# Kernel tuning notes

Hardware: AMD Instinct MI355X
Metric: run time of the kernel (lower is better)

Reference implementation:

```python
"""Hybrid bidirectional encoder block (Hymba-style parallel head groups), one layer,
applied with the same parameters to two request groups.

Inputs:
  x_prompt (BATCH, SEQ, D_MODEL), x_sample (DEC_BATCH, DEC_SEQ, D_MODEL)
  c_prompt (BATCH, D_MODEL),      c_sample (DEC_BATCH, D_MODEL)  conditioning vectors
  per-layer weights with a leading DEPTH axis.
Outputs: (y_prompt (BATCH, SEQ, D_MODEL), y_sample (DEC_BATCH, DEC_SEQ, D_MODEL)).

Layer:  adaLN(c) -> 6 modulation vectors (shift/scale/gate for two sub-layers)
  h = RMSNorm(x)*(1+scale1)+shift1
  [q|k|v|u] = h @ w_in                      (one combined input projection)
  head group A: 2-D neighbourhood attention over the 64-wide token grid with
                QK-norm and a learned per-head 2-D relative position bias
  head group B: multi-scale centred mean pooling (2,4,8,16) minus identity,
                per-group linear map, per-channel scale
  x = x + gate1 * (concat(A, B) @ w_out)
  h = RMSNorm(x)*(1+scale2)+shift2
  x = x + gate2 * ( silu(dwconv3(h@w_up)_gate) * dwconv3(h@w_up)_val ) @ w_down
"""
import jax, jax.numpy as jnp
from jax import lax

D_MODEL = 1024
BATCH = 8
SEQ = 2048
DEPTH = 1
DEC_BATCH = 2
DEC_SEQ = 8192

GRID_W = 64
MIX_WIDTH = D_MODEL
ATT_WIDTH = MIX_WIDTH // 2
HEAD_DIM = 64
N_HEADS = ATT_WIDTH // HEAD_DIM
POOL_WIDTH = MIX_WIDTH - ATT_WIDTH
POOL_WINDOWS = (2, 4, 8, 16)
N_POOL = len(POOL_WINDOWS)
POOL_GROUP_DIM = POOL_WIDTH // N_POOL
IN_WIDTH = 3 * ATT_WIDTH + POOL_WIDTH
WIN_ROWS = 8
WIN_COLS = 16
D_FF = 2816
CONV_W = 3
EPS = 1e-6


def rmsnorm(x, g):
    xf = x.astype(jnp.float32)
    y = xf * lax.rsqrt(jnp.mean(xf * xf, axis=-1, keepdims=True) + EPS)
    return (y * g.astype(jnp.float32)).astype(x.dtype)


def neighborhood_attention(q, k, v, rpb):
    B, T, H, hd = q.shape
    rows = T // GRID_W
    kh = min(WIN_ROWS, rows)
    kw = WIN_COLS
    qg = q.reshape(B, rows, GRID_W, H, hd)
    kg = k.reshape(B, rows, GRID_W, H, hd)
    vg = v.reshape(B, rows, GRID_W, H, hd)
    cols = jnp.arange(GRID_W)
    col_start = jnp.clip(cols - kw // 2, 0, GRID_W - kw)
    col_idx = col_start[:, None] + jnp.arange(kw)[None, :]
    dc = col_idx - cols[:, None] + (WIN_COLS - 1)
    scale = HEAD_DIM ** -0.5

    def row_block(r):
        rs = jnp.clip(r - kh // 2, 0, rows - kh)
        q_r = lax.dynamic_index_in_dim(qg, r, axis=1, keepdims=False)
        k_rows = lax.dynamic_slice_in_dim(kg, rs, kh, axis=1)
        v_rows = lax.dynamic_slice_in_dim(vg, rs, kh, axis=1)
        k_nb = k_rows[:, :, col_idx]
        v_nb = v_rows[:, :, col_idx]
        s = jnp.einsum('bqhd,biqjhd->bhqij', q_r, k_nb)
        dr = rs + jnp.arange(kh) - r + (WIN_ROWS - 1)
        bias = rpb[:, dr[None, :, None], dc[:, None, :]]
        s = s.astype(jnp.float32) * scale + bias.astype(jnp.float32)[None]
        p = jax.nn.softmax(s.reshape(B, H, GRID_W, kh * kw), axis=-1)
        p = p.reshape(B, H, GRID_W, kh, kw).astype(v.dtype)
        return jnp.einsum('bhqij,biqjhd->bqhd', p, v_nb)

    out = lax.map(row_block, jnp.arange(rows))
    return jnp.transpose(out, (1, 0, 2, 3, 4)).reshape(B, T, H * hd)


def multiscale_pool(u, w_pool, pool_scale):
    B, T, _ = u.shape
    ug = u.reshape(B, T, N_POOL, POOL_GROUP_DIM).astype(jnp.float32)
    cs = jnp.concatenate([jnp.zeros((B, 1, N_POOL, POOL_GROUP_DIM), jnp.float32),
                          jnp.cumsum(ug, axis=1)], axis=1)
    t = jnp.arange(T)
    means = []
    for g, w in enumerate(POOL_WINDOWS):
        lo = jnp.clip(t - w // 2, 0, T)
        hi = jnp.clip(t - w // 2 + w, 0, T)
        cnt = (hi - lo).astype(jnp.float32)
        means.append((cs[:, hi, g] - cs[:, lo, g]) / cnt[None, :, None])
    mixed = (jnp.stack(means, axis=2) - ug).astype(u.dtype)
    y = jnp.einsum('btgc,gcd->btgd', mixed, w_pool)
    return y.reshape(B, T, POOL_WIDTH) * pool_scale


def dwconv3(x, w, b):
    xp = jnp.pad(x, ((0, 0), (1, 1), (0, 0)))
    return xp[:, :-2] * w[0] + xp[:, 1:-1] * w[1] + xp[:, 2:] * w[2] + b


def encoder_layer(x, c, w_ada, b_ada, norm1_g, norm2_g, w_in, q_norm_g, k_norm_g,
                  rpb, w_pool, pool_scale, w_out, w_up, conv_w, conv_b, w_down):
    B, T, D = x.shape
    mod = jnp.einsum('bd,de->be', jax.nn.silu(c), w_ada) + b_ada
    sh1, sc1, g1, sh2, sc2, g2 = jnp.split(mod[:, None, :], 6, axis=-1)

    h = rmsnorm(x, norm1_g) * (1 + sc1) + sh1
    proj = jnp.einsum('btd,de->bte', h, w_in)
    q, k, v, u = jnp.split(proj, [ATT_WIDTH, 2 * ATT_WIDTH, 3 * ATT_WIDTH], axis=-1)
    q = rmsnorm(q.reshape(B, T, N_HEADS, HEAD_DIM), q_norm_g)
    k = rmsnorm(k.reshape(B, T, N_HEADS, HEAD_DIM), k_norm_g)
    v = v.reshape(B, T, N_HEADS, HEAD_DIM)
    a = neighborhood_attention(q, k, v, rpb)
    p = multiscale_pool(u, w_pool, pool_scale)
    mixed = jnp.einsum('bte,ed->btd', jnp.concatenate([a, p], axis=-1), w_out)
    x = x + g1 * mixed

    h = rmsnorm(x, norm2_g) * (1 + sc2) + sh2
    up = dwconv3(jnp.einsum('btd,df->btf', h, w_up), conv_w, conv_b)
    gate, val = jnp.split(up, 2, axis=-1)
    y = jnp.einsum('btf,fd->btd', jax.nn.silu(gate) * val, w_down)
    return x + g2 * y


def setup_inputs(seed: int = 0) -> dict:
    key = jax.random.key(seed)
    ks = jax.random.split(key, 24)
    nrm = jax.random.normal
    L, D, F = DEPTH, D_MODEL, D_FF
    f32 = jnp.float32
    conv_center = jnp.zeros((CONV_W, 1), f32).at[CONV_W // 2].set(1.0)
    return {
        "x_prompt": nrm(ks[0], (BATCH, SEQ, D), f32),
        "x_sample": nrm(ks[1], (DEC_BATCH, DEC_SEQ, D), f32),
        "c_prompt": nrm(ks[2], (BATCH, D), f32),
        "c_sample": nrm(ks[3], (DEC_BATCH, D), f32),
        "w_ada": nrm(ks[4], (L, D, 6 * D), f32) * (0.5 * D ** -0.5),
        "b_ada": nrm(ks[5], (L, 6 * D), f32) * 0.02,
        "norm1_g": 1.0 + 0.05 * nrm(ks[6], (L, D), f32),
        "norm2_g": 1.0 + 0.05 * nrm(ks[7], (L, D), f32),
        "w_in": nrm(ks[8], (L, D, IN_WIDTH), f32) * D ** -0.5,
        "q_norm_g": 1.0 + 0.05 * nrm(ks[9], (L, HEAD_DIM), f32),
        "k_norm_g": 1.0 + 0.05 * nrm(ks[10], (L, HEAD_DIM), f32),
        "rpb": 0.5 * nrm(ks[11], (L, N_HEADS, 2 * WIN_ROWS - 1, 2 * WIN_COLS - 1), f32),
        "w_pool": nrm(ks[12], (L, N_POOL, POOL_GROUP_DIM, POOL_GROUP_DIM), f32) * POOL_GROUP_DIM ** -0.5,
        "pool_scale": 1.0 + 0.1 * nrm(ks[13], (L, POOL_WIDTH), f32),
        "w_out": nrm(ks[14], (L, MIX_WIDTH, D), f32) * MIX_WIDTH ** -0.5,
        "w_up": nrm(ks[15], (L, D, 2 * F), f32) * D ** -0.5,
        "conv_w": conv_center[None] + 0.2 * nrm(ks[16], (L, CONV_W, 2 * F), f32),
        "conv_b": 0.02 * nrm(ks[17], (L, 2 * F), f32),
        "w_down": nrm(ks[18], (L, F, D), f32) * F ** -0.5,
    }


def reference(x_prompt, x_sample, c_prompt, c_sample, w_ada, b_ada, norm1_g, norm2_g,
              w_in, q_norm_g, k_norm_g, rpb, w_pool, pool_scale, w_out, w_up,
              conv_w, conv_b, w_down):
    y_prompt = x_prompt
    y_sample = x_sample
    for l in range(DEPTH):
        params = (w_ada[l], b_ada[l], norm1_g[l], norm2_g[l], w_in[l], q_norm_g[l],
                  k_norm_g[l], rpb[l], w_pool[l], pool_scale[l], w_out[l], w_up[l],
                  conv_w[l], conv_b[l], w_down[l])
        y_prompt = encoder_layer(y_prompt, c_prompt, *params)
        y_sample = encoder_layer(y_sample, c_sample, *params)
    return (y_prompt, y_sample)
```

## Files before the change

### kernel.hip

```cpp
#include <hip/hip_runtime.h>
#include <cstdio>
#include <cstdint>

constexpr int D = 1024, MT = 32768, NPR = 16384, INW = 2048, ATTW = 512, HD = 64, NH = 8, FF = 2816, FF2 = 5632, NBATCH = 10, MODW = 6144;
constexpr float EPS = 1e-6f;

namespace pg8 {
#define PG8_LAS __attribute__((address_space(3)))
typedef unsigned short bf16_t;
typedef short bf16x8 __attribute__((ext_vector_type(8)));
typedef float f32x4 __attribute__((ext_vector_type(4)));
typedef unsigned u32x4 __attribute__((ext_vector_type(4)));
constexpr int BM = 256, BK = 64, HALF = 128, HTB = HALF * BK * 2  , STAGE_BYTES = 8 * HTB, NXCD = 8, WGM = 8;

__host__ __device__ __forceinline__ int lds_byte(int r, int c) { const int st = (r >> 4) * 2 + (c >> 5), rr = r & 15, cc = c & 31, ob = rr * 64 + cc * 2; return st * 1024 + (ob ^ (((ob >> 9) & 1) << 5)); }
__host__ __device__ __forceinline__ void stage_rc(int b, int& R, int& C) { const int st = b / 1024, sb = b % 1024, swz = sb ^ (((sb >> 9) & 1) << 5); R = (st >> 1) * 16 + swz / 64; C = (st & 1) * 32 + (swz % 64) / 2; }
__host__ __device__ __forceinline__ int perm32(int rho) { const int n = rho >> 4, i = rho & 15; return 8 * (i >> 2) + 4 * n + (i & 3); }

struct Unit { int pm, pn; };
struct Gemm { const bf16_t* A; const bf16_t* Bt; int M, N, K; };

struct StaticOrder {
    int nM, nN, nwg, G, c;
    __host__ __device__ void init(int M, int N, int G_, int c_) { nM = M / BM; nN = N / BM; nwg = nM * nN; G = G_; c = c_; }
    __host__ __device__ bool next(int i, Unit& u) const {
        const long L = (long)i * G + c; if (L >= nwg) return false;
        int wgid = (int)L; { const int q = nwg / NXCD, r = nwg % NXCD, xcd = wgid % NXCD, off = wgid / NXCD; wgid = (xcd < r ? xcd * (q + 1) : r * (q + 1) + (xcd - r) * q) + off; }
        const int nig = WGM * nN, gid = wgid / nig, fm = gid * WGM, gsz = (nM - fm) < WGM ? (nM - fm) : WGM;
        u.pm = fm + ((wgid % nig) % gsz); u.pn = (wgid % nig) / gsz; return true;
    }
    __device__ __forceinline__ void a_ready(const Unit&) const {}
    __device__ __forceinline__ void done(const Unit&) const {}
};

template <class Epi, class Sched, bool ALIGN_EPI = false, bool SP2 = false>
__device__ __forceinline__ void gemm_phase(PG8_LAS unsigned char* lds, const Gemm g, const Sched& S, const Epi& E) {
    const int tid = threadIdx.x, wid = __builtin_amdgcn_readfirstlane(tid >> 6), lane = tid & 63, wr = wid >> 2, wc = wid & 3, fr = lane & 15, fq = lane >> 4;
    const int K = g.K, nt = K / BK;
    unsigned voffA[2], voffB[2];
#pragma unroll
    for (int i = 0; i < 2; ++i) { int R, C; stage_rc(tid * 16 + i * 8192, R, C); const int Rb = Epi::PERM ? ((R & ~31) + perm32(R & 31)) : R;
        const int Ra = Epi::PERMA ? ((R & 64) + 4 * (R & 15) + ((R >> 4) & 3)) : R;
        voffA[i] = (unsigned)(Ra * K + C) * 2u; voffB[i] = (unsigned)(Rb * K + C) * 2u; }
    const size_t kstep = (size_t)(BK * 2);
    const size_t hstep = (size_t)HALF * K * 2;
    const size_t tstep = 2 * hstep;
    const unsigned ldsw = (unsigned)wid * 1024u;
    const int aoff = lds_byte(wr * 64 + fr, fq * 8), boff = lds_byte(wc * 32 + fr, fq * 8);
#define PG8_SA(b, h) (((b) * 2 + (h)) * HTB)
#define PG8_SB(b, h) ((4 + (b) * 2 + (h)) * HTB)
#define PG8_STAGE(bufoff, gbase, voff) do { _Pragma("unroll") for (int _i = 0; _i < 2; ++_i) \
        __builtin_amdgcn_global_load_lds((const unsigned*)((const char*)(gbase) + (voff)[_i]), (PG8_LAS unsigned*)(lds + (bufoff) + ldsw + _i * 8192), 16, 0, 0); } while (0)
#define PG8_LDA(dst, b, h) do { _Pragma("unroll") for (int m = 0; m < 4; ++m) _Pragma("unroll") for (int k = 0; k < 2; ++k) dst[m][k] = *(const PG8_LAS bf16x8*)(lds + PG8_SA(b, h) + aoff + m * 2048 + k * 1024); } while (0)
#define PG8_LDB(dst, b, h) do { _Pragma("unroll") for (int n = 0; n < 2; ++n) _Pragma("unroll") for (int k = 0; k < 2; ++k) dst[n][k] = *(const PG8_LAS bf16x8*)(lds + PG8_SB(b, h) + boff + n * 2048 + k * 1024); } while (0)
#define PG8_MMA(ai, bj, At, Bt) do { __builtin_amdgcn_s_setprio(1); _Pragma("unroll") for (int m = 0; m < 4; ++m) _Pragma("unroll") for (int n = 0; n < 2; ++n) _Pragma("unroll") for (int k = 0; k < 2; ++k) \
        acc[ai][bj][m][n] = __builtin_amdgcn_mfma_f32_16x16x32_bf16(Bt[n][k], At[m][k], acc[ai][bj][m][n], 0, 0, 0); __builtin_amdgcn_s_setprio(0); } while (0)
#define PG8_WAIT_V(n) asm volatile("s_waitcnt vmcnt(" #n ")" ::: "memory")
#define PG8_WAIT_L(n) asm volatile("s_waitcnt lgkmcnt(" #n ")" ::: "memory")
#define PG8_BAR __builtin_amdgcn_s_barrier()
#define PG8_SCHED __builtin_amdgcn_sched_barrier(0)
    Unit cur, nxt; int ui = 0;
    if (!S.next(0, cur)) return;
    f32x4 acc[2][2][4][2];
#pragma unroll
    for (int a = 0; a < 2; ++a)
#pragma unroll
        for (int b = 0; b < 2; ++b)
#pragma unroll
            for (int m = 0; m < 4; ++m)
#pragma unroll
                for (int n = 0; n < 2; ++n) acc[a][b][m][n] = (f32x4){0.f, 0.f, 0.f, 0.f};
    bf16x8 At[4][2], B0[2][2], B1[2][2];
    const char* cA = (const char*)g.A + (size_t)cur.pm * tstep; const char* cB = (const char*)g.Bt + (size_t)cur.pn * tstep;
    S.a_ready(cur);
    if constexpr (SP2) {
        PG8_STAGE(PG8_SB(0, 0), cB, voffB); PG8_STAGE(PG8_SB(0, 1), cB + hstep, voffB); PG8_STAGE(PG8_SA(0, 0), cA, voffA); PG8_STAGE(PG8_SA(0, 1), cA + hstep, voffA);
        if (wr == 1) PG8_BAR;
        PG8_WAIT_V(2); PG8_BAR;
        PG8_STAGE(PG8_SB(1, 0), cB + kstep, voffB); PG8_STAGE(PG8_SA(1, 0), cA + kstep, voffA); PG8_STAGE(PG8_SB(1, 1), cB + hstep + kstep, voffB);
        PG8_WAIT_V(6); PG8_BAR;
    } else {
        PG8_STAGE(PG8_SB(0, 0), cB, voffB); PG8_STAGE(PG8_SA(0, 0), cA, voffA); PG8_STAGE(PG8_SB(0, 1), cB + hstep, voffB); PG8_STAGE(PG8_SA(0, 1), cA + hstep, voffA);
        if (wr == 1) PG8_BAR;
        PG8_WAIT_V(4); PG8_BAR;
        PG8_STAGE(PG8_SB(1, 0), cB + kstep, voffB); PG8_STAGE(PG8_SA(1, 0), cA + kstep, voffA); PG8_STAGE(PG8_SB(1, 1), cB + hstep + kstep, voffB);
        PG8_WAIT_V(6); PG8_BAR;
    }
    for (;;) {
        const bool has_next = S.next(ui + 1, nxt);
        const char* nA = has_next ? (const char*)g.A + (size_t)nxt.pm * tstep : cA; const char* nB = has_next ? (const char*)g.Bt + (size_t)nxt.pn * tstep : cB;
        for (int t = 0; t < nt; t += 2) {
            const bool last = (t == nt - 2);
            const char* a1 = cA + (size_t)(t + 1) * kstep;
            const char* a2 = last ? nA : cA + (size_t)(t + 2) * kstep; const char* b2 = last ? nB : cB + (size_t)(t + 2) * kstep;
            const char* a3 = a2 + kstep; const char* b3 = b2 + kstep;
            if (last && has_next) S.a_ready(nxt);
            if constexpr (SP2) {
            PG8_LDB(B0, 0, 0); PG8_LDB(B1, 0, 1); PG8_SCHED; PG8_LDA(At, 0, 0); PG8_STAGE(PG8_SA(1, 1), a1 + hstep, voffA);
            PG8_WAIT_V(8); PG8_WAIT_L(0); PG8_BAR; PG8_MMA(0, 0, At, B0); PG8_MMA(0, 1, At, B1); PG8_BAR; PG8_SCHED;
            PG8_LDA(At, 0, 1); PG8_STAGE(PG8_SB(0, 0), b2, voffB); PG8_STAGE(PG8_SB(0, 1), b2 + hstep, voffB); PG8_STAGE(PG8_SA(0, 0), a2, voffA);
            PG8_WAIT_V(8); PG8_WAIT_L(0); PG8_BAR; PG8_MMA(1, 0, At, B0); PG8_MMA(1, 1, At, B1); PG8_BAR; PG8_SCHED;
            PG8_LDB(B0, 1, 0); PG8_LDB(B1, 1, 1); PG8_SCHED; PG8_LDA(At, 1, 0); PG8_STAGE(PG8_SA(0, 1), a2 + hstep, voffA);
            PG8_WAIT_V(8); PG8_WAIT_L(0); PG8_BAR; PG8_MMA(0, 0, At, B0); PG8_MMA(0, 1, At, B1); PG8_BAR; PG8_SCHED;
            PG8_LDA(At, 1, 1); PG8_STAGE(PG8_SB(1, 0), b3, voffB); PG8_STAGE(PG8_SB(1, 1), b3 + hstep, voffB); PG8_STAGE(PG8_SA(1, 0), a3, voffA);
            PG8_WAIT_V(8); PG8_WAIT_L(0); PG8_BAR; PG8_MMA(1, 0, At, B0); PG8_MMA(1, 1, At, B1); PG8_BAR; PG8_SCHED;
            } else {
            PG8_LDB(B0, 0, 0); PG8_SCHED; PG8_LDA(At, 0, 0); PG8_STAGE(PG8_SA(1, 1), a1 + hstep, voffA);
            PG8_WAIT_L(8); PG8_BAR; PG8_WAIT_L(0); PG8_MMA(0, 0, At, B0); PG8_BAR; PG8_SCHED;
            PG8_LDB(B1, 0, 1); PG8_STAGE(PG8_SB(0, 0), b2, voffB);
            PG8_BAR; PG8_WAIT_L(0); PG8_MMA(0, 1, At, B1); PG8_BAR;
            PG8_LDA(At, 0, 1); PG8_STAGE(PG8_SA(0, 0), a2, voffA);
            PG8_BAR; PG8_WAIT_L(0); PG8_MMA(1, 0, At, B0); PG8_BAR; PG8_SCHED;
            PG8_STAGE(PG8_SB(0, 1), b2 + hstep, voffB);
            PG8_WAIT_V(6); PG8_BAR; PG8_MMA(1, 1, At, B1); PG8_BAR;
            PG8_LDB(B0, 1, 0); PG8_SCHED; PG8_LDA(At, 1, 0); PG8_STAGE(PG8_SA(0, 1), a2 + hstep, voffA);
            PG8_WAIT_L(8); PG8_BAR; PG8_WAIT_L(0); PG8_MMA(0, 0, At, B0); PG8_BAR; PG8_SCHED;
            PG8_LDB(B1, 1, 1); PG8_STAGE(PG8_SB(1, 0), b3, voffB);
            PG8_BAR; PG8_WAIT_L(0); PG8_MMA(0, 1, At, B1); PG8_BAR;
            PG8_LDA(At, 1, 1); PG8_STAGE(PG8_SA(1, 0), a3, voffA);
            PG8_BAR; PG8_WAIT_L(0); PG8_MMA(1, 0, At, B0); PG8_BAR; PG8_SCHED;
            PG8_STAGE(PG8_SB(1, 1), b3 + hstep, voffB);
            PG8_WAIT_V(6); PG8_BAR; PG8_MMA(1, 1, At, B1); PG8_BAR;
            }
        }
        if constexpr (ALIGN_EPI) { if (wr == 0) PG8_BAR; }
        if constexpr (!Epi::AFTER_DRAIN) { E(acc, cur, wr, wc, fr, fq); S.done(cur); }
        if (!has_next) break;
#pragma unroll
        for (int a = 0; a < 2; ++a)
#pragma unroll
            for (int b = 0; b < 2; ++b)
#pragma unroll
                for (int m = 0; m < 4; ++m)
#pragma unroll
                    for (int n = 0; n < 2; ++n) acc[a][b][m][n] = (f32x4){0.f, 0.f, 0.f, 0.f};
        cur = nxt; cA = nA; cB = nB; ++ui;
        if constexpr (ALIGN_EPI) { if (wr == 1) PG8_BAR; }
    }
    PG8_WAIT_V(0);
    if constexpr (!ALIGN_EPI) { if (wr == 0) PG8_BAR; }
    PG8_BAR;
    if constexpr (Epi::AFTER_DRAIN) { E.fused(acc, cur, wr, wc, fr, fq, lds, wid, lane); S.done(cur); }
#undef PG8_SA
#undef PG8_SB
#undef PG8_STAGE
#undef PG8_LDA
#undef PG8_LDB
#undef PG8_MMA
#undef PG8_WAIT_V
#undef PG8_WAIT_L
#undef PG8_BAR
#undef PG8_SCHED
}
}
#ifndef PG8_SP2
#define PG8_SP2 true
#endif
#ifndef PG8_ALIGN
#define PG8_ALIGN true
#endif
constexpr size_t MiB = 1u << 20;
constexpr size_t WS_CTL = 0, CTL_ZERO_BYTES = 3 * MiB;
constexpr size_t OFF_MOD = 65536, OFF_C2 = 327680, OFF_RSS2 = 589824, OFF_HSS = 1 * MiB;
constexpr size_t WS_WUP = 3 * MiB, WS_WDN = 3 * MiB, WS_SMALL = 14 * MiB, WS_H1 = 16 * MiB, WS_MIXB = 16 * MiB, WS_ACT = 80 * MiB, WS_CAT = 80 * MiB, WS_WIN = 144 * MiB, WS_WOUT = 148 * MiB;
constexpr size_t DO_PROJ = 0, DO_XG2 = 0, DO_EDGE = 64 * MiB;
constexpr size_t WS_END = 256 * MiB;
constexpr int CW_BAR = 4096;
constexpr int RING_OFF = 0, RING_BYTES = 131072, LDSCTL_OFF = RING_BYTES, MISC_OFF = LDSCTL_OFF + 320, LDS_BYTES = 147456;
constexpr int NWAVES = 8;
constexpr int XCH_OFF = LDSCTL_OFF + 1024;
constexpr int BIAS_OFF = LDSCTL_OFF + 1024, RK_OFF = LDSCTL_OFF + 4096;

#define GAS __attribute__((address_space(1)))
#define LAS __attribute__((address_space(3)))
typedef unsigned short bf16;
typedef unsigned v4u __attribute__((ext_vector_type(4)));
typedef unsigned v2u __attribute__((ext_vector_type(2)));
using pg8::f32x4;
#define LDS_WAIT() asm volatile("s_waitcnt lgkmcnt(0)" ::: "memory")
#define VM_WAIT() asm volatile("s_waitcnt vmcnt(0)" ::: "memory")
__device__ __forceinline__ unsigned f2bf(float f) { unsigned u = __builtin_bit_cast(unsigned, f); return (u + 0x7fffu + ((u >> 16) & 1u)) >> 16; }
__device__ __forceinline__ unsigned pk2(float lo, float hi) { return f2bf(lo) | (f2bf(hi) << 16); }
__device__ __forceinline__ float bflo(unsigned w) { return __builtin_bit_cast(float, w << 16); }
__device__ __forceinline__ float bfhi(unsigned w) { return __builtin_bit_cast(float, w & 0xffff0000u); }
__device__ __forceinline__ unsigned cvt_pk(float lo, float hi) { unsigned r; asm volatile("v_cvt_pk_bf16_f32 %0, %1, %2" : "=v"(r) : "v"(lo), "v"(hi)); return r; }
__device__ __forceinline__ int batch_of_row(int row) { return row < NPR ? (row >> 11) : 8 + ((row - NPR) >> 13); }
__device__ __forceinline__ int batch_of_tile(int pm) { return pm < 64 ? (pm >> 3) : 8 + ((pm - 64) >> 5); }
__device__ __forceinline__ int permcol(int n) { const int f = n < FF ? n : n - FF; return (f >> 7) * 256 + (f & 127) + (n < FF ? 0 : 128); }
__device__ __forceinline__ float wave_sum(float v) {
#pragma unroll
    for (int o = 1; o < 64; o <<= 1) v += __shfl_xor(v, o);
    return v;
}
__device__ __forceinline__ float silu_f(float x) { return x / (1.0f + __expf(-x)); }

#define XB_TMO      128
#define XB_XCNT(j)  (256  + 64 * (j))
#define XB_XSUB(j)  (1280 + 64 * (j))
#define XB_XGEN(j)  (2304 + 64 * (j))
#define XB_TOP      3328
#define XB_TOPGEN   3392
#define XCD_BAR_WORDS 3456
#define XB_SPIN_CAP (1u << 18)

__device__ __forceinline__ unsigned xb_ld(unsigned* p)              { return __hip_atomic_load(p, __ATOMIC_RELAXED, __HIP_MEMORY_SCOPE_AGENT); }
__device__ __forceinline__ unsigned xb_add(unsigned* p, unsigned v) { return __hip_atomic_fetch_add(p, v, __ATOMIC_RELAXED, __HIP_MEMORY_SCOPE_AGENT); }
__device__ __forceinline__ unsigned xb_xcc_id() { return (unsigned)__builtin_amdgcn_s_getreg((3 << 11) | 20) & 0xFu; }
#define XB_SPIN(cond, bar) do { unsigned _sp = 0; while (cond) { __builtin_amdgcn_s_sleep(1); \
    if ((++_sp & 255u) == 0u) { if (xb_ld(&(bar)[XB_TMO])) break; if (_sp > XB_SPIN_CAP) { atomicAdd(&(bar)[XB_TMO], 1u); break; } } } } while (0)

struct XcdBarrier {
    unsigned* bar; unsigned x;
    volatile LAS unsigned* st;
};

__device__ __forceinline__ XcdBarrier xcd_barrier_post(unsigned* bar, volatile LAS unsigned* st) {
    XcdBarrier b; b.bar = bar; b.x = xb_xcc_id(); b.st = st;
    if (threadIdx.x == 0) (void)xb_add(&bar[XB_XCNT(b.x)], 1u);
    return b;
}
__device__ __forceinline__ void xcd_barrier_complete(unsigned* bar, unsigned x, unsigned& nloc, unsigned& nx) {
    const unsigned G = gridDim.x * gridDim.y * gridDim.z;
    unsigned sum, cnt, mine, sp = 0u;
    for (;;) {
        sum = 0u; cnt = 0u; mine = 0u;
#pragma unroll
        for (unsigned j = 0; j < 16; ++j) { const unsigned c = xb_ld(&bar[XB_XCNT(j)]); sum += c; cnt += (c > 0u) ? 1u : 0u; mine = (j == x) ? c : mine; }
        if (sum == G) break;
        __builtin_amdgcn_s_sleep(1);
        if ((++sp & 255u) == 0u) { if (xb_ld(&bar[XB_TMO])) break; if (sp > XB_SPIN_CAP) { atomicAdd(&bar[XB_TMO], 1u); break; } }
    }
    nloc = mine > 0u ? mine : 1u; nx = cnt > 0u ? cnt : 1u;
}

__device__ __forceinline__ void xcd_barrier(const XcdBarrier& b) {
    asm volatile("s_waitcnt vmcnt(0)" ::: "memory");
    __syncthreads();
    if (threadIdx.x == 0) {
        unsigned* bar = b.bar;
        __builtin_amdgcn_s_waitcnt(0);
        unsigned nloc = b.st[0], nx = b.st[1];
        if (nloc == 0u) { xcd_barrier_complete(bar, b.x, nloc, nx); b.st[0] = nloc; b.st[1] = nx; }
        const unsigned old = xb_add(&bar[XB_XSUB(b.x)], 1u);
        const unsigned gen = old / nloc;
        if (old + 1u == (gen + 1u) * nloc) {
            __builtin_amdgcn_fence(__ATOMIC_RELEASE, "agent");
            asm volatile("s_waitcnt vmcnt(0)" ::: "memory");
            const unsigned og = xb_add(&bar[XB_TOP], 1u);
            const unsigned tg = og / nx;
            if (og + 1u == (tg + 1u) * nx) xb_add(&bar[XB_TOPGEN], 1u);
            else XB_SPIN(xb_ld(&bar[XB_TOPGEN]) == tg, bar);
            __builtin_amdgcn_fence(__ATOMIC_ACQUIRE, "agent");
            xb_add(&bar[XB_XGEN(b.x)], 1u);
            asm volatile("s_waitcnt vmcnt(0)" ::: "memory");
        } else {
            XB_SPIN(xb_ld(&bar[XB_XGEN(b.x)]) == gen, bar);
            __builtin_amdgcn_fence(__ATOMIC_ACQUIRE, "agent");
            asm volatile("s_waitcnt vmcnt(0)" ::: "memory");
        }
    }
    __syncthreads();
}
typedef const f32x4 (&AccRef)[2][2][4][2];
__device__ __forceinline__ float modv(const float* macc, const float* b_ada, int b, int j) { return macc[b * MODW + j] + b_ada[j]; }
__device__ __forceinline__ f32x4 modv4(const float* macc, const float* b_ada, int b, int j) { return *(const f32x4*)(macc + b * MODW + j) + *(const f32x4*)(b_ada + j); }

struct EpiProj {
    static constexpr bool PERM = true, PERMA = false, AFTER_DRAIN = false;
    bf16* O; float* hss;
    __device__ __forceinline__ void operator()(AccRef acc, const pg8::Unit& u, int wr, int wc, int fr, int fq) const {
        const int row0 = u.pm * 256 + wr * 64 + fr, col0 = u.pn * 256 + wc * 32 + 8 * fq;
#pragma unroll
        for (int ai = 0; ai < 2; ++ai)
#pragma unroll
            for (int m = 0; m < 4; ++m) { bf16* rowp = O + (size_t)(row0 + ai * 128 + m * 16) * INW + col0;
#pragma unroll
                for (int bj = 0; bj < 2; ++bj) { const f32x4 v0 = acc[ai][bj][m][0], v1 = acc[ai][bj][m][1];
                    v4u w; w.x = cvt_pk(v0[0], v0[1]); w.y = cvt_pk(v0[2], v0[3]); w.z = cvt_pk(v1[0], v1[1]); w.w = cvt_pk(v1[2], v1[3]);
                    *(v4u*)(rowp + bj * 128) = w; } }
        if (u.pn < 4) {
#pragma unroll
            for (int ai = 0; ai < 2; ++ai)
#pragma unroll
                for (int m = 0; m < 4; ++m)
#pragma unroll
                    for (int bj = 0; bj < 2; ++bj) { const f32x4 v0 = acc[ai][bj][m][0], v1 = acc[ai][bj][m][1];
                        float s = ((v0[0] * v0[0] + v0[1] * v0[1]) + (v0[2] * v0[2] + v0[3] * v0[3])) + ((v1[0] * v1[0] + v1[1] * v1[1]) + (v1[2] * v1[2] + v1[3] * v1[3]));
                        s += __shfl_xor(s, 16); s += __shfl_xor(s, 32);
                        if (fq == 0) atomicAdd(hss + (size_t)(4 * u.pn + 2 * bj + (wc >> 1)) * MT + row0 + ai * 128 + m * 16, s); }
        }
    }
};
struct EpiOut {
    static constexpr bool PERM = false, PERMA = false, AFTER_DRAIN = false;
    const float* xp; const float* xs; bf16* mixb; bf16* xg2; float* rss2; const float* macc; const float* b_ada; const float* n2g;
    __device__ __forceinline__ void operator()(AccRef acc, const pg8::Unit& u, int wr, int wc, int fr, int fq) const {
        const int b = batch_of_tile(u.pm), row0 = u.pm * 256 + wr * 64 + fr, col0 = u.pn * 256 + wc * 32 + 4 * fq;
        float ss[2][4];
#pragma unroll
        for (int ai = 0; ai < 2; ++ai)
#pragma unroll
            for (int m = 0; m < 4; ++m) ss[ai][m] = 0.f;
#pragma unroll
        for (int bj = 0; bj < 2; ++bj)
#pragma unroll
            for (int n = 0; n < 2; ++n) {
                const int c = col0 + bj * 128 + n * 16;
                const f32x4 g1 = modv4(macc, b_ada, b, 2 * D + c), G2 = *(const f32x4*)(n2g + c) * (modv4(macc, b_ada, b, 4 * D + c) + 1.0f);
#pragma unroll
                for (int ai = 0; ai < 2; ++ai)
#pragma unroll
                    for (int m = 0; m < 4; ++m) {
                        const int row = row0 + ai * 128 + m * 16;
                        const float* xrow = row < NPR ? xp + (size_t)row * D : xs + (size_t)(row - NPR) * D;
                        const f32x4 av = acc[ai][bj][m][n];
                        const f32x4 v = *(const f32x4*)(xrow + c) + g1 * av;
                        v2u mw; mw.x = cvt_pk(av[0], av[1]); mw.y = cvt_pk(av[2], av[3]);
                        *(v2u*)(mixb + (size_t)row * D + c) = mw;
                        ss[ai][m] += (v[0] * v[0] + v[1] * v[1]) + (v[2] * v[2] + v[3] * v[3]);
                        const f32x4 g = v * G2; v2u w; w.x = cvt_pk(g[0], g[1]); w.y = cvt_pk(g[2], g[3]);
                        *(v2u*)(xg2 + (size_t)row * D + c) = w;
                    }
            }
#pragma unroll
        for (int ai = 0; ai < 2; ++ai)
#pragma unroll
            for (int m = 0; m < 4; ++m) { float s = ss[ai][m]; s += __shfl_xor(s, 16); s += __shfl_xor(s, 32);
                if (fq == 0) atomicAdd(rss2 + row0 + ai * 128 + m * 16, s); }
    }
};
__device__ __forceinline__ float dpp_shr1(float old, float src) { return __builtin_bit_cast(float, __builtin_amdgcn_update_dpp(__builtin_bit_cast(int, old), __builtin_bit_cast(int, src), 0x111, 0xf, 0xf, false)); }
__device__ __forceinline__ float dpp_shl1(float old, float src) { return __builtin_bit_cast(float, __builtin_amdgcn_update_dpp(__builtin_bit_cast(int, old), __builtin_bit_cast(int, src), 0x101, 0xf, 0xf, false)); }
struct EpiConvAct {
    static constexpr bool PERM = true, PERMA = true, AFTER_DRAIN = false;
    bf16* act; float* edge; const float* rss2; const float* c2; const float* convp; const float* cbp; LAS float* X;
    __device__ __forceinline__ void operator()(AccRef acc, const pg8::Unit& u, int wr, int wc, int fr, int fq) const {
        const int b = batch_of_tile(u.pm), colL = wc * 32 + 8 * fq, colg = u.pn * 256 + colL;
        f32x4 rs[2];
#pragma unroll
        for (int ai = 0; ai < 2; ++ai) { const f32x4 q = *(const f32x4*)(rss2 + u.pm * 256 + 128 * ai + 64 * wr + 4 * fr);
            rs[ai][0] = rsqrtf(q[0] * (1.0f / D) + EPS); rs[ai][1] = rsqrtf(q[1] * (1.0f / D) + EPS); rs[ai][2] = rsqrtf(q[2] * (1.0f / D) + EPS); rs[ai][3] = rsqrtf(q[3] * (1.0f / D) + EPS); }
#pragma unroll
        for (int bj = 0; bj < 2; ++bj)
#pragma unroll
            for (int n = 0; n < 2; ++n) { const f32x4 c2v = *(const f32x4*)(c2 + b * FF2 + colg + 128 * bj + 4 * n);
#pragma unroll
                for (int ai = 0; ai < 2; ++ai) { const int rb = 2 * ai + wr;
                    if (fr == 0)  *(LAS f32x4*)(X + (rb * 2 + 0) * 256 + 128 * bj + colL + 4 * n) = acc[ai][bj][0][n] * rs[ai][0] + c2v;
                    if (fr == 15) *(LAS f32x4*)(X + (rb * 2 + 1) * 256 + 128 * bj + colL + 4 * n) = acc[ai][bj][3][n] * rs[ai][3] + c2v; } }
        asm volatile("s_waitcnt lgkmcnt(0)" ::: "memory"); __builtin_amdgcn_s_barrier(); asm volatile("" ::: "memory");
#pragma unroll
        for (int ai = 0; ai < 2; ++ai) { const int rb = 2 * ai + wr;
#pragma unroll
            for (int n = 0; n < 2; ++n) {
                f32x4 cv[2][4];
#pragma unroll
                for (int bj = 0; bj < 2; ++bj) { const int col = colg + 128 * bj + 4 * n;
                    const f32x4 c2v = *(const f32x4*)(c2 + b * FF2 + col);
                    const f32x4 w0 = *(const f32x4*)(convp + col), w1 = *(const f32x4*)(convp + FF2 + col), w2 = *(const f32x4*)(convp + 2 * FF2 + col), cb = *(const f32x4*)(cbp + col);
                    f32x4 U[4];
#pragma unroll
                    for (int m = 0; m < 4; ++m) U[m] = acc[ai][bj][m][n] * rs[ai][m] + c2v;
                    const f32x4 zero = {0.f, 0.f, 0.f, 0.f};
                    const f32x4 above = rb > 0 ? *(const LAS f32x4*)(X + ((rb - 1) * 2 + 1) * 256 + 128 * bj + colL + 4 * n) : zero;
                    const f32x4 below = rb < 3 ? *(const LAS f32x4*)(X + ((rb + 1) * 2 + 0) * 256 + 128 * bj + colL + 4 * n) : zero;
                    f32x4 up0, dn3;
#pragma unroll
                    for (int e = 0; e < 4; ++e) { up0[e] = dpp_shr1(above[e], U[3][e]); dn3[e] = dpp_shl1(below[e], U[0][e]); }
                    cv[bj][0] = w0 * up0 + w1 * U[0] + w2 * U[1] + cb;
                    cv[bj][1] = w0 * U[0] + w1 * U[1] + w2 * U[2] + cb;
                    cv[bj][2] = w0 * U[1] + w1 * U[2] + w2 * U[3] + cb;
                    cv[bj][3] = w0 * U[2] + w1 * U[3] + w2 * dn3 + cb;
                    if (rb == 0 && fr == 0) { float* ep = edge + ((size_t)u.pm * 4 + 0) * FF2 + col; *(f32x4*)ep = U[0]; *(f32x4*)(ep + FF2) = U[1]; }
                    if (rb == 3 && fr == 15) { float* ep = edge + ((size_t)u.pm * 4 + 2) * FF2 + col; *(f32x4*)ep = U[2]; *(f32x4*)(ep + FF2) = U[3]; }
                }
#pragma unroll
                for (int m = 0; m < 4; ++m) {
                    const int tr = 128 * ai + 64 * wr + 4 * fr + m;
                    f32x4 av;
#pragma unroll
                    for (int e = 0; e < 4; ++e) { const float g = cv[0][m][e]; av[e] = g * __builtin_amdgcn_rcpf(1.0f + __builtin_amdgcn_exp2f(g * -1.4426950408889634f)) * cv[1][m][e]; }
                    v2u w; w.x = cvt_pk(av[0], av[1]); w.y = cvt_pk(av[2], av[3]);
                    if (tr != 0 && tr != 255) *(v2u*)(act + (size_t)(u.pm * 256 + tr) * FF + u.pn * 128 + colL + 4 * n) = w;
                }
            }
        }
    }
};
struct EpiDown {
    static constexpr bool PERM = false, PERMA = false, AFTER_DRAIN = false;
    const float* xp; const float* xs; const bf16* mixb; float* out; const float* macc; const float* b_ada;
    __device__ __forceinline__ void operator()(AccRef acc, const pg8::Unit& u, int wr, int wc, int fr, int fq) const {
        const int b = batch_of_tile(u.pm), row0 = u.pm * 256 + wr * 64 + fr, col0 = u.pn * 256 + wc * 32 + 4 * fq;
#pragma unroll
        for (int bj = 0; bj < 2; ++bj)
#pragma unroll
            for (int n = 0; n < 2; ++n) {
                const int c = col0 + bj * 128 + n * 16;
                const f32x4 g1 = modv4(macc, b_ada, b, 2 * D + c), g2 = modv4(macc, b_ada, b, 5 * D + c);
#pragma unroll
                for (int ai = 0; ai < 2; ++ai)
#pragma unroll
                    for (int m = 0; m < 4; ++m) { const int row = row0 + ai * 128 + m * 16;
                        const float* xrow = row < NPR ? xp + (size_t)row * D : xs + (size_t)(row - NPR) * D;
                        const v2u mw = *(const v2u*)(mixb + (size_t)row * D + c);
                        f32x4 mv; mv[0] = bflo(mw.x); mv[1] = bfhi(mw.x); mv[2] = bflo(mw.y); mv[3] = bfhi(mw.y);
                        *(f32x4*)(out + (size_t)row * D + c) = *(const f32x4*)(xrow + c) + g1 * mv + g2 * acc[ai][bj][m][n]; }
            }
    }
};

__device__ __forceinline__ void transpose_item(const float* W, int ldw, int k0, int n0, bf16* WT, int ldt, int drow0, int kd0, LAS float* scr, int lane) {
#pragma unroll 8
    for (int i = 0; i < 32; ++i) { const int kk = 2 * i + (lane >> 5); scr[kk * 33 + (lane & 31)] = W[(size_t)(k0 + kk) * ldw + n0 + (lane & 31)]; }
    LDS_WAIT(); asm volatile("" ::: "memory");
    const int c = lane & 7;
#pragma unroll
    for (int j = 0; j < 4; ++j) { const int n = (lane >> 3) + 8 * j; const LAS float* s = scr + (8 * c) * 33 + n;
        v4u o; o.x = pk2(s[0 * 33], s[1 * 33]); o.y = pk2(s[2 * 33], s[3 * 33]); o.z = pk2(s[4 * 33], s[5 * 33]); o.w = pk2(s[6 * 33], s[7 * 33]);
        *(v4u*)(WT + (size_t)(drow0 + n) * ldt + kd0 + 8 * c) = o; }
    LDS_WAIT(); asm volatile("" ::: "memory");
}
__device__ __forceinline__ void gemv10_item(const float* W, int ldw, int k0, int n, LAS float* sb, float* dst, int dstride, int dcol) {
    float acc[NBATCH];
#pragma unroll
    for (int b = 0; b < NBATCH; ++b) acc[b] = 0.f;
#pragma unroll 4
    for (int kk = 0; kk < 64; ++kk) {
        const float w = W[(size_t)(k0 + kk) * ldw + n];
        const f32x4 s0 = *(const LAS f32x4*)(sb + kk * 12), s1 = *(const LAS f32x4*)(sb + kk * 12 + 4), s2 = *(const LAS f32x4*)(sb + kk * 12 + 8);
        acc[0] += w * s0[0]; acc[1] += w * s0[1]; acc[2] += w * s0[2]; acc[3] += w * s0[3];
        acc[4] += w * s1[0]; acc[5] += w * s1[1]; acc[6] += w * s1[2]; acc[7] += w * s1[3];
        acc[8] += w * s2[0]; acc[9] += w * s2[1];
    }
#pragma unroll
    for (int b = 0; b < NBATCH; ++b) atomicAdd(dst + (size_t)b * dstride + dcol, acc[b]);
    LDS_WAIT(); asm volatile("" ::: "memory");
}

struct Args { const float* in[19]; float* out; unsigned char* ws; int ph_lo, ph_hi, row0, nrows; };
enum { I_XP = 0, I_XS, I_CP, I_CS, I_WADA, I_BADA, I_N1G, I_N2G, I_WIN, I_QNG, I_KNG, I_RPB, I_WPOOL, I_PSCALE, I_WOUT, I_WUP, I_CONVW, I_CONVB, I_WDOWN };
constexpr int N_PHASES = 8;
#ifndef MK_ONE_LAUNCH
#define MK_ONE_LAUNCH 1
#endif

__global__ void __launch_bounds__(NWAVES * 64, 2) fwd(Args a) {
    extern __shared__ __attribute__((aligned(16))) unsigned char lds_raw[];
    LAS unsigned char* lds = (LAS unsigned char*)lds_raw;
    volatile LAS unsigned* MISC = (volatile LAS unsigned*)(lds + MISC_OFF);
    const int tid = threadIdx.x, lane = tid & 63, wave = __builtin_amdgcn_readfirstlane(tid >> 6);
    const int G = gridDim.x; const int bx = blockIdx.x; const int vcu = (G % 8 == 0) ? (bx % 8) * (G / 8) + bx / 8 : bx;
    const int gw = vcu * NWAVES + wave, NGW = G * NWAVES;
    unsigned char* ws = a.ws;
    unsigned* ctl = (unsigned*)(ws + WS_CTL);
    float* macc = (float*)(ws + OFF_MOD); float* c2acc = (float*)(ws + OFF_C2); float* rss2 = (float*)(ws + OFF_RSS2); float* hss = (float*)(ws + OFF_HSS);
    bf16* WinT = (bf16*)(ws + WS_WIN); bf16* WoT = (bf16*)(ws + WS_WOUT); bf16* WupT = (bf16*)(ws + WS_WUP); bf16* WdT = (bf16*)(ws + WS_WDN);
    float* convp = (float*)(ws + WS_SMALL); float* cbp = convp + 3 * FF2;
    bf16* H1 = (bf16*)(ws + WS_H1); bf16* MIXB = (bf16*)(ws + WS_MIXB); bf16* CAT = (bf16*)(ws + WS_CAT); bf16* ACT = (bf16*)(ws + WS_ACT);
    unsigned char* dob = (unsigned char*)a.out;
    bf16* PROJ = (bf16*)(dob + DO_PROJ); bf16* XG2 = (bf16*)(dob + DO_XG2); float* EDGE = (float*)(dob + DO_EDGE);
    const float* b_ada = a.in[I_BADA];

    for (int u = tid; u < (LDS_BYTES - LDSCTL_OFF) / 4; u += NWAVES * 64) ((LAS unsigned*)(lds + LDSCTL_OFF))[u] = 0u;
    __syncthreads();
    const bool one_launch = (a.ph_lo == 0 && a.ph_hi == N_PHASES);
    XcdBarrier bar; bar.bar = ctl + CW_BAR; bar.x = 0; bar.st = nullptr;
    if (one_launch) bar = xcd_barrier_post(ctl + CW_BAR, MISC + 8);
#define IN(k) (a.ph_lo <= (k) && (k) < a.ph_hi)
#define SEAM(k) do { if (IN(k) && IN((k) + 1)) xcd_barrier(bar); } while (0)

    if (IN(0)) {
        LAS float* scr = (LAS float*)(lds + RING_OFF + wave * 16384);
        constexpr int I0 = 16 * 64, I1 = I0 + 8 * 32, I2 = I1 + 16 * 176, I3 = I2, I4 = I3 + 16 * 96, I5 = I4 + 4 * 16 * 16, I6 = I5 + 88;
        for (int it = gw; it < I6; it += NGW) {
            if (it < I0) { const int kb = it / 64, nb = it % 64; transpose_item(a.in[I_WIN], INW, 64 * kb, 32 * nb, WinT, D, 32 * nb, 64 * kb, scr, lane); }
            else if (it < I1) { const int r = it - I0, kb = r / 32, nb = r % 32; transpose_item(a.in[I_WOUT], D, 64 * kb, 32 * nb, WoT, D, 32 * nb, 64 * kb, scr, lane); }
            else if (it < I2) { const int r = it - I1, kb = r / 176, nb = r % 176; transpose_item(a.in[I_WUP], FF2, 64 * kb, 32 * nb, WupT, D, permcol(32 * nb), 64 * kb, scr, lane); }
            else if (it < I4) {
                const int r = it - I3, kc = r / 96, nc = r % 96, k = 64 * kc + lane;
#pragma unroll
                for (int b = 0; b < NBATCH; ++b) { const float c = b < 8 ? a.in[I_CP][b * D + k] : a.in[I_CS][(b - 8) * D + k]; scr[lane * 12 + b] = silu_f(c); }
                LDS_WAIT(); asm volatile("" ::: "memory");
                gemv10_item(a.in[I_WADA], MODW, 64 * kc, 64 * nc + lane, scr, macc, MODW, 64 * nc + lane);
            }
            else if (it < I5) {
                const int r = it - I4, g = r / 256, cb = (r / 16) % 16, nb = r % 16, n = 64 * nb + lane;
                float acc[8];
#pragma unroll
                for (int i = 0; i < 8; ++i) acc[i] = 0.f;
                const float* wp = a.in[I_WPOOL] + (size_t)(g * 128 + 8 * cb) * 128;
                for (int d = 0; d < 128; ++d) {
                    const float wo = a.in[I_WOUT][(size_t)(ATTW + g * 128 + d) * D + n] * a.in[I_PSCALE][g * 128 + d];
#pragma unroll
                    for (int i = 0; i < 8; ++i) acc[i] += wp[i * 128 + d] * wo;
                }
                v4u o; o.x = pk2(acc[0], acc[1]); o.y = pk2(acc[2], acc[3]); o.z = pk2(acc[4], acc[5]); o.w = pk2(acc[6], acc[7]);
                *(v4u*)(WoT + (size_t)n * D + ATTW + g * 128 + 8 * cb) = o;
            }
            else { const int n = 64 * (it - I5) + lane, pc = permcol(n);
                convp[pc] = a.in[I_CONVW][n]; convp[FF2 + pc] = a.in[I_CONVW][FF2 + n]; convp[2 * FF2 + pc] = a.in[I_CONVW][2 * FF2 + n]; cbp[pc] = a.in[I_CONVB][n]; }
        }
    }
    SEAM(0);

    if (IN(1)) {
        LAS float* scr = (LAS float*)(lds + RING_OFF + wave * 16384);
        for (int it = gw; it < 16 * 88; it += NGW) {
            const int kc = it / 88, nc = it % 88, k = 64 * kc + lane;
#pragma unroll
            for (int b = 0; b < NBATCH; ++b) scr[lane * 12 + b] = modv(macc, b_ada, b, 3 * D + k);
            LDS_WAIT(); asm volatile("" ::: "memory");
            gemv10_item(a.in[I_WUP], FF2, 64 * kc, 64 * nc + lane, scr, c2acc, FF2, permcol(64 * nc) + lane);
        }
        for (int r0 = gw * 16; r0 < MT; r0 += NGW * 16) {
            const int b = batch_of_row(r0);
            f32x4 Gv[4], Sv[4];
#pragma unroll
            for (int j = 0; j < 4; ++j) { const int c = 4 * lane + 256 * j; Gv[j] = *(const f32x4*)(a.in[I_N1G] + c) * (modv4(macc, b_ada, b, D + c) + 1.0f); Sv[j] = modv4(macc, b_ada, b, c); }
            for (int rr = 0; rr < 16; ++rr) {
                const int row = r0 + rr; const float* xrow = row < NPR ? a.in[I_XP] + (size_t)row * D : a.in[I_XS] + (size_t)(row - NPR) * D;
                f32x4 v[4]; float s = 0.f;
#pragma unroll
                for (int j = 0; j < 4; ++j) { v[j] = *(const f32x4*)(xrow + 4 * lane + 256 * j); s += (v[j][0] * v[j][0] + v[j][1] * v[j][1]) + (v[j][2] * v[j][2] + v[j][3] * v[j][3]); }
                const float rstd = rsqrtf(wave_sum(s) * (1.0f / D) + EPS);
#pragma unroll
                for (int j = 0; j < 4; ++j) { const f32x4 h = v[j] * rstd * Gv[j] + Sv[j]; v2u w; w.x = pk2(h[0], h[1]); w.y = pk2(h[2], h[3]);
                    *(v2u*)(H1 + (size_t)row * D + 4 * lane + 256 * j) = w; }
            }
        }
    }
    SEAM(1);

    if (IN(2)) {
        pg8::Gemm g{H1, WinT, MT, INW, D}; pg8::StaticOrder S; S.init(MT, INW, G, bx);
        EpiProj E{PROJ, hss};
        pg8::gemm_phase<EpiProj, pg8::StaticOrder, PG8_ALIGN, PG8_SP2>(lds + RING_OFF, g, S, E);
    }
    SEAM(2);

    if (IN(3)) {
        typedef short bf16x8 __attribute__((ext_vector_type(8)));
        typedef short s16x4 __attribute__((ext_vector_type(4)));
        LAS float* tbl = (LAS float*)(lds + BIAS_OFF);
        LAS float* rkr = (LAS float*)(lds + RK_OFF);
        const int fq = lane >> 4, l15 = lane & 15, tq = l15 >> 2, tp = lane & 3;
        const int pr = wave >> 2, j = wave & 3, cb0 = j < 2 ? 0 : 1;
        for (int task = vcu; task < 256; task += G) {
            int b, h, r0, rows;
            if (task < 128) { b = task >> 4; h = (task >> 1) & 7; r0 = (task & 1) * 16; rows = 32; }
            else { const int t2 = task - 128; b = 8 + (t2 >> 6); h = (t2 >> 3) & 7; r0 = (t2 & 7) * 16; rows = 128; }
            const int base = b < 8 ? b * 2048 : NPR + (b - 8) * 8192;
            __syncthreads();
            { const int dr = tid >> 5, dc = tid & 31; tbl[tid] = (dr < 15 && dc < 31) ? a.in[I_RPB][h * 465 + dr * 31 + dc] * 1.4426950408889634f : -1e30f; }
            int dco[3][4];
            { const int qc = 16 * j + l15, cs = min(max(qc - 8, 0), 48);
#pragma unroll
              for (int cbk = 0; cbk < 3; ++cbk)
#pragma unroll
                  for (int e = 0; e < 4; ++e) { const int kc = 16 * (cb0 + cbk) + 4 * fq + e; dco[cbk][e] = (kc >= cs && kc < cs + 16) ? (kc - qc + 15) : 31; } }
            int voff[4];
#pragma unroll
            for (int db = 0; db < 4; ++db) voff[db] = (4 * fq + tq) * 128 + 16 * ((2 * db + (tp >> 1)) ^ (4 * (fq & 1) + tq)) + 8 * (tp & 1);
#define STAGE_VROW(kr) do { const int kr_ = (kr); const int slot_ = kr_ & 15; const int tc_ = 8 * wave + (lane >> 3), c16_ = (lane & 7) ^ (tc_ & 7); \
                const bf16* src_ = PROJ + (size_t)(base + kr_ * 64 + tc_) * INW + 2 * ATTW + h * 64 + 8 * c16_; \
                __builtin_amdgcn_global_load_lds((const unsigned*)src_, (LAS unsigned*)(lds + RING_OFF + slot_ * 8192 + wave * 1024), 16, 0, 0); \
                if (wave == 0) rkr[slot_ * 64 + lane] = rsqrtf(hss[(size_t)(8 + h) * MT + base + kr_ * 64 + lane] * (1.0f / 64.0f) + EPS) * 1.4426950408889634f; } while (0)
            int staged_hi;
            { const int lo0 = min(max(r0 - 4, 0), rows - 8), hi0 = min(max(r0 + 1 - 4, 0), rows - 8) + 7;
              for (int kr = lo0; kr <= hi0; ++kr) STAGE_VROW(kr);
              staged_hi = hi0; }
#pragma unroll 1
            for (int p = 0; p < 8; ++p) {
                VM_WAIT(); LDS_WAIT(); __syncthreads();
                if (p < 7) { const int hin = min(max(r0 + 2 * p + 3 - 4, 0), rows - 8) + 7; for (int kr = staged_hi + 1; kr <= hin; ++kr) STAGE_VROW(kr); staged_hi = max(staged_hi, hin); }
                const int r = r0 + 2 * p + pr, rs = min(max(r - 4, 0), rows - 8), dr0 = rs - r + 7;
                const int qrow = base + r * 64 + 16 * j + l15;
                bf16x8 qf[2];
                { const float rqs = rsqrtf(hss[(size_t)h * MT + qrow] * (1.0f / 64.0f) + EPS) * 0.125f;
#pragma unroll
                  for (int ks = 0; ks < 2; ++ks) { const int d0 = 32 * ks + 8 * fq;
                      const v4u w = *(const v4u*)(PROJ + (size_t)qrow * INW + h * 64 + d0);
                      const f32x4 g0 = *(const f32x4*)(a.in[I_QNG] + d0) * *(const f32x4*)(a.in[I_KNG] + d0) * rqs, g1 = *(const f32x4*)(a.in[I_QNG] + d0 + 4) * *(const f32x4*)(a.in[I_KNG] + d0 + 4) * rqs;
                      v4u o; o.x = pk2(bflo(w.x) * g0[0], bfhi(w.x) * g0[1]); o.y = pk2(bflo(w.y) * g0[2], bfhi(w.y) * g0[3]); o.z = pk2(bflo(w.z) * g1[0], bfhi(w.z) * g1[1]); o.w = pk2(bflo(w.w) * g1[2], bfhi(w.w) * g1[3]);
                      qf[ks] = __builtin_bit_cast(bf16x8, o); } }
                f32x4 sc[24]; float mx = -3e38f;
#pragma unroll
                for (int i = 0; i < 8; ++i)
#pragma unroll
                    for (int cbk = 0; cbk < 3; ++cbk) {
                        const int tok = base + (rs + i) * 64 + 16 * (cb0 + cbk) + l15;
                        const bf16* kp = PROJ + (size_t)tok * INW + ATTW + h * 64 + 8 * fq;
                        const bf16x8 k0 = *(const bf16x8*)kp, k1 = *(const bf16x8*)(kp + 32);
                        f32x4 c = {0.f, 0.f, 0.f, 0.f};
                        c = __builtin_amdgcn_mfma_f32_16x16x32_bf16(k0, qf[0], c, 0, 0, 0);
                        c = __builtin_amdgcn_mfma_f32_16x16x32_bf16(k1, qf[1], c, 0, 0, 0);
                        const f32x4 rk = *(const LAS f32x4*)(rkr + ((rs + i) & 15) * 64 + 16 * (cb0 + cbk) + 4 * fq);
                        const LAS float* tb = tbl + (dr0 + i) * 32;
                        f32x4 s; s[0] = c[0] * rk[0] + tb[dco[cbk][0]]; s[1] = c[1] * rk[1] + tb[dco[cbk][1]]; s[2] = c[2] * rk[2] + tb[dco[cbk][2]]; s[3] = c[3] * rk[3] + tb[dco[cbk][3]];
                        sc[3 * i + cbk] = s; mx = fmaxf(fmaxf(mx, fmaxf(s[0], s[1])), fmaxf(s[2], s[3]));
                    }
                mx = fmaxf(mx, __shfl_xor(mx, 16)); mx = fmaxf(mx, __shfl_xor(mx, 32));
                float lsum = 0.f;
#pragma unroll
                for (int kb = 0; kb < 24; ++kb) { f32x4 e; e[0] = __builtin_amdgcn_exp2f(sc[kb][0] - mx); e[1] = __builtin_amdgcn_exp2f(sc[kb][1] - mx); e[2] = __builtin_amdgcn_exp2f(sc[kb][2] - mx); e[3] = __builtin_amdgcn_exp2f(sc[kb][3] - mx);
                    sc[kb] = e; lsum += (e[0] + e[1]) + (e[2] + e[3]); }
                lsum += __shfl_xor(lsum, 16); lsum += __shfl_xor(lsum, 32);
                f32x4 oacc[4];
#pragma unroll
                for (int db = 0; db < 4; ++db) oacc[db] = (f32x4){0.f, 0.f, 0.f, 0.f};
#pragma unroll
                for (int t = 0; t < 12; ++t) {
                    const int kbA = 2 * t, kbB = 2 * t + 1, iA = kbA / 3, cA = kbA % 3, iB = kbB / 3, cB = kbB % 3;
                    v4u pw; pw.x = cvt_pk(sc[kbA][0], sc[kbA][1]); pw.y = cvt_pk(sc[kbA][2], sc[kbA][3]); pw.z = cvt_pk(sc[kbB][0], sc[kbB][1]); pw.w = cvt_pk(sc[kbB][2], sc[kbB][3]);
                    const bf16x8 pf = __builtin_bit_cast(bf16x8, pw);
                    const LAS unsigned char* vA = lds + RING_OFF + ((rs + iA) & 15) * 8192 + (cb0 + cA) * 2048, * vB = lds + RING_OFF + ((rs + iB) & 15) * 8192 + (cb0 + cB) * 2048;
#pragma unroll
                    for (int db = 0; db < 4; ++db) {
                        const s16x4 va = __builtin_bit_cast(s16x4, __builtin_amdgcn_ds_read_tr16_b64_v4i16((LAS s16x4*)(vA + voff[db])));
                        const s16x4 vb = __builtin_bit_cast(s16x4, __builtin_amdgcn_ds_read_tr16_b64_v4i16((LAS s16x4*)(vB + voff[db])));
                        bf16x8 vf; vf[0] = va[0]; vf[1] = va[1]; vf[2] = va[2]; vf[3] = va[3]; vf[4] = vb[0]; vf[5] = vb[1]; vf[6] = vb[2]; vf[7] = vb[3];
                        oacc[db] = __builtin_amdgcn_mfma_f32_16x16x32_bf16(vf, pf, oacc[db], 0, 0, 0);
                    }
                }
                const float il = 1.0f / lsum;
#pragma unroll
                for (int db = 0; db < 4; ++db) { v2u w; w.x = cvt_pk(oacc[db][0] * il, oacc[db][1] * il); w.y = cvt_pk(oacc[db][2] * il, oacc[db][3] * il);
                    *(v2u*)(CAT + (size_t)qrow * D + h * 64 + 16 * db + 4 * fq) = w; }
            }
#undef STAGE_VROW
        }
        for (int u = vcu; u < 512; u += G) {
            int b, r, rows;
            if (u < 256) { b = u >> 5; r = u & 31; rows = 32; } else { b = 8 + ((u - 256) >> 7); r = (u - 256) & 127; rows = 128; }
            const int base = b < 8 ? b * 2048 : NPR + (b - 8) * 8192, T = rows * 64;
#pragma unroll 1
            for (int k = 0; k < 8; ++k) {
                const int idx = tid + 512 * k, tl = idx >> 6, ch = idx & 63, g = ch >> 4, hw = 1 << g;
                const int t = r * 64 + tl, lo = max(t - hw, 0), hi = min(t + hw, T);
                float sacc[8];
#pragma unroll
                for (int i = 0; i < 8; ++i) sacc[i] = 0.f;
                for (int s = lo; s < hi; ++s) { const v4u w = *(const v4u*)(PROJ + (size_t)(base + s) * INW + 3 * ATTW + 8 * ch);
                    sacc[0] += bflo(w.x); sacc[1] += bfhi(w.x); sacc[2] += bflo(w.y); sacc[3] += bfhi(w.y); sacc[4] += bflo(w.z); sacc[5] += bfhi(w.z); sacc[6] += bflo(w.w); sacc[7] += bfhi(w.w); }
                const float ic = 1.0f / (float)(hi - lo);
                const v4u w = *(const v4u*)(PROJ + (size_t)(base + t) * INW + 3 * ATTW + 8 * ch);
                v4u ow; ow.x = pk2(sacc[0] * ic - bflo(w.x), sacc[1] * ic - bfhi(w.x)); ow.y = pk2(sacc[2] * ic - bflo(w.y), sacc[3] * ic - bfhi(w.y));
                ow.z = pk2(sacc[4] * ic - bflo(w.z), sacc[5] * ic - bfhi(w.z)); ow.w = pk2(sacc[6] * ic - bflo(w.w), sacc[7] * ic - bfhi(w.w));
                *(v4u*)(CAT + (size_t)(base + t) * D + ATTW + 8 * ch) = ow;
            }
        }
    }
    SEAM(3);

    if (IN(4)) {
        pg8::Gemm g{CAT, WoT, MT, D, D}; pg8::StaticOrder S; S.init(MT, D, G, bx);
        EpiOut E{a.in[I_XP], a.in[I_XS], MIXB, XG2, rss2, macc, b_ada, a.in[I_N2G]};
        pg8::gemm_phase<EpiOut, pg8::StaticOrder, PG8_ALIGN, PG8_SP2>(lds + RING_OFF, g, S, E);
    }
    SEAM(4);

    if (IN(5)) {
        pg8::Gemm g{XG2, WupT, MT, FF2, D}; pg8::StaticOrder S; S.init(MT, FF2, G, bx);
        EpiConvAct E{ACT, EDGE, rss2, c2acc, convp, cbp, (LAS float*)(lds + XCH_OFF)};
        pg8::gemm_phase<EpiConvAct, pg8::StaticOrder, PG8_ALIGN, PG8_SP2>(lds + RING_OFF, g, S, E);
    }
    SEAM(5);

    if (IN(6)) {
        LAS float* scr = (LAS float*)(lds + RING_OFF + wave * 16384);
        for (int it = gw; it < 44 * 32; it += NGW) { const int kb = it / 32, nb = it % 32; transpose_item(a.in[I_WDOWN], D, 64 * kb, 32 * nb, WdT, FF, 32 * nb, 64 * kb, scr, lane); }
        for (int idx = vcu * 512 + tid; idx < 256 * (FF / 8); idx += G * 512) {
            const int br = idx / (FF / 8), f = 8 * (idx % (FF / 8)), gcol = (f >> 7) * 256 + (f & 127);
            const int pm = br >> 1, last = br & 1, row = pm * 256 + (last ? 255 : 0);
            const int b = batch_of_row(row), t = row < NPR ? (row & 2047) : ((row - NPR) & 8191), T = b < 8 ? 2048 : 8192;
            const float* em; const float* e0; const float* ep;
            if (!last) { em = EDGE + ((size_t)(pm - 1) * 4 + 3) * FF2; e0 = EDGE + ((size_t)pm * 4 + 0) * FF2; ep = EDGE + ((size_t)pm * 4 + 1) * FF2; }
            else       { em = EDGE + ((size_t)pm * 4 + 2) * FF2; e0 = EDGE + ((size_t)pm * 4 + 3) * FF2; ep = EDGE + ((size_t)(pm + 1) * 4 + 0) * FF2; }
            const bool hm = t > 0, hp = t < T - 1;
            float res[2][8];
#pragma unroll
            for (int part = 0; part < 2; ++part) {
                const int col = gcol + 128 * part;
#pragma unroll
                for (int hh = 0; hh < 2; ++hh) {
                    const int c = col + 4 * hh; const f32x4 zero = {0.f, 0.f, 0.f, 0.f};
                    const f32x4 um = hm ? *(const f32x4*)(em + c) : zero, u0 = *(const f32x4*)(e0 + c), up = hp ? *(const f32x4*)(ep + c) : zero;
                    const f32x4 w0 = *(const f32x4*)(convp + c), w1 = *(const f32x4*)(convp + FF2 + c), w2 = *(const f32x4*)(convp + 2 * FF2 + c), cb = *(const f32x4*)(cbp + c);
                    const f32x4 r = w0 * um + w1 * u0 + w2 * up + cb;
                    res[part][4 * hh + 0] = r[0]; res[part][4 * hh + 1] = r[1]; res[part][4 * hh + 2] = r[2]; res[part][4 * hh + 3] = r[3];
                }
            }
            v4u ow; ow.x = pk2(silu_f(res[0][0]) * res[1][0], silu_f(res[0][1]) * res[1][1]); ow.y = pk2(silu_f(res[0][2]) * res[1][2], silu_f(res[0][3]) * res[1][3]);
            ow.z = pk2(silu_f(res[0][4]) * res[1][4], silu_f(res[0][5]) * res[1][5]); ow.w = pk2(silu_f(res[0][6]) * res[1][6], silu_f(res[0][7]) * res[1][7]);
            *(v4u*)(ACT + (size_t)row * FF + f) = ow;
        }
    }
    SEAM(6);

    if (IN(7)) {
        pg8::Gemm g{ACT, WdT, MT, D, FF}; pg8::StaticOrder S; S.init(MT, D, G, bx);
        EpiDown E{a.in[I_XP], a.in[I_XS], MIXB, a.out, macc, b_ada};
        pg8::gemm_phase<EpiDown, pg8::StaticOrder, PG8_ALIGN, PG8_SP2>(lds + RING_OFF, g, S, E);
    }
#undef IN
#undef SEAM
}

extern "C" void kernel_launch(void* const* d_in, const int* in_sizes, int n_in, void* d_out, int out_size, void* d_ws, size_t ws_size, hipStream_t stream) {
    static int grid = 0;
    if (grid == 0) {
        if (n_in != 19 || out_size != MT * D || ws_size < WS_END) { fprintf(stderr, "kernel_launch: unexpected shapes (n_in %d, out %d, ws %zu)\n", n_in, out_size, ws_size); grid = -1; return; }
        int dev = 0, cus = 0;
        if (hipGetDevice(&dev) != hipSuccess || hipDeviceGetAttribute(&cus, hipDeviceAttributeMultiprocessorCount, dev) != hipSuccess) { grid = -1; return; }
        if (hipFuncSetAttribute((const void*)fwd, hipFuncAttributeMaxDynamicSharedMemorySize, LDS_BYTES) != hipSuccess) { fprintf(stderr, "kernel_launch: hipFuncSetAttribute failed\n"); grid = -1; return; }
        (void)hipGetLastError();
        grid = cus;
    }
    if (grid < 0) return;
    if (hipMemsetAsync((char*)d_ws + WS_CTL, 0, CTL_ZERO_BYTES, stream) != hipSuccess) return;
    Args a{};
    for (int i = 0; i < 19; ++i) a.in[i] = (const float*)d_in[i];
    a.out = (float*)d_out; a.ws = (unsigned char*)d_ws;
#if MK_ONE_LAUNCH
    a.ph_lo = 0; a.ph_hi = N_PHASES; a.row0 = 0; a.nrows = 0; hipLaunchKernelGGL(fwd, dim3(grid), dim3(NWAVES * 64), LDS_BYTES, stream, a);
#else
    for (int ph = 0; ph < N_PHASES; ++ph) { a.ph_lo = ph; a.ph_hi = ph + 1; hipLaunchKernelGGL(fwd, dim3(grid), dim3(NWAVES * 64), LDS_BYTES, stream, a); }
#endif
}
```

Baseline: 1.218 ms.

## Overlap pooling with neighborhood attention via separate K/V rings and add phase probes

Restructures the attention phase so that K and V use separate LDS rings (9-row V ring), which raises LDS to 160 KiB. Multi-scale mean pooling moves from a separate serial loop into waves 4-7 working alongside the attention waves, and it now uses a register sliding window instead of per-token full sums. The ConvAct epilogue is reordered so RMS scaling is applied in place and silu is computed per half to reduce register pressure, and the thread id is pinned with an empty asm to keep it in a VGPR. Also adds compile-time probe repetition loops (off by default) that scale atomics to zero on repeat passes.

```diff
diff --git a/kernel.hip b/kernel.hip
--- a/kernel.hip
+++ b/kernel.hip
@@ -35,7 +35,8 @@
 
 template <class Epi, class Sched, bool ALIGN_EPI = false, bool SP2 = false>
 __device__ __forceinline__ void gemm_phase(PG8_LAS unsigned char* lds, const Gemm g, const Sched& S, const Epi& E) {
-    const int tid = threadIdx.x, wid = __builtin_amdgcn_readfirstlane(tid >> 6), lane = tid & 63, wr = wid >> 2, wc = wid & 3, fr = lane & 15, fq = lane >> 4;
+    int tid_ = threadIdx.x; asm volatile("" : "+v"(tid_));
+    const int tid = tid_, wid = __builtin_amdgcn_readfirstlane(tid >> 6), lane = tid & 63, wr = wid >> 2, wc = wid & 3, fr = lane & 15, fq = lane >> 4;
     const int K = g.K, nt = K / BK;
     unsigned voffA[2], voffB[2];
 #pragma unroll
@@ -166,10 +167,12 @@
 constexpr size_t DO_PROJ = 0, DO_XG2 = 0, DO_EDGE = 64 * MiB;
 constexpr size_t WS_END = 256 * MiB;
 constexpr int CW_BAR = 4096;
-constexpr int RING_OFF = 0, RING_BYTES = 131072, LDSCTL_OFF = RING_BYTES, MISC_OFF = LDSCTL_OFF + 320, LDS_BYTES = 147456;
+constexpr int RING_OFF = 0, RING_BYTES = 131072;
+constexpr int XCH_OFF = 131072;
+constexpr int KRING_OFF = 0, VRING_OFF = 73728;
+constexpr int BIAS_OFF = 147456, RK_OFF = 149504;
+constexpr int LDSCTL_OFF = 155648, MISC_OFF = LDSCTL_OFF + 320, LDS_BYTES = 163840;
 constexpr int NWAVES = 8;
-constexpr int XCH_OFF = LDSCTL_OFF + 1024;
-constexpr int BIAS_OFF = LDSCTL_OFF + 1024, RK_OFF = LDSCTL_OFF + 4096;
 
 #define GAS __attribute__((address_space(1)))
 #define LAS __attribute__((address_space(3)))
@@ -267,7 +270,7 @@
 
 struct EpiProj {
     static constexpr bool PERM = true, PERMA = false, AFTER_DRAIN = false;
-    bf16* O; float* hss;
+    bf16* O; float* hss; float asc;
     __device__ __forceinline__ void operator()(AccRef acc, const pg8::Unit& u, int wr, int wc, int fr, int fq) const {
         const int row0 = u.pm * 256 + wr * 64 + fr, col0 = u.pn * 256 + wc * 32 + 8 * fq;
 #pragma unroll
@@ -287,13 +290,13 @@
                     for (int bj = 0; bj < 2; ++bj) { const f32x4 v0 = acc[ai][bj][m][0], v1 = acc[ai][bj][m][1];
                         float s = ((v0[0] * v0[0] + v0[1] * v0[1]) + (v0[2] * v0[2] + v0[3] * v0[3])) + ((v1[0] * v1[0] + v1[1] * v1[1]) + (v1[2] * v1[2] + v1[3] * v1[3]));
                         s += __shfl_xor(s, 16); s += __shfl_xor(s, 32);
-                        if (fq == 0) atomicAdd(hss + (size_t)(4 * u.pn + 2 * bj + (wc >> 1)) * MT + row0 + ai * 128 + m * 16, s); }
+                        if (fq == 0) atomicAdd(hss + (size_t)(4 * u.pn + 2 * bj + (wc >> 1)) * MT + row0 + ai * 128 + m * 16, s * asc); }
         }
     }
 };
 struct EpiOut {
     static constexpr bool PERM = false, PERMA = false, AFTER_DRAIN = false;
-    const float* xp; const float* xs; bf16* mixb; bf16* xg2; float* rss2; const float* macc; const float* b_ada; const float* n2g;
+    const float* xp; const float* xs; bf16* mixb; bf16* xg2; float* rss2; const float* macc; const float* b_ada; const float* n2g; float asc;
     __device__ __forceinline__ void operator()(AccRef acc, const pg8::Unit& u, int wr, int wc, int fr, int fq) const {
         const int b = batch_of_tile(u.pm), row0 = u.pm * 256 + wr * 64 + fr, col0 = u.pn * 256 + wc * 32 + 4 * fq;
         float ss[2][4];
@@ -326,7 +329,7 @@
         for (int ai = 0; ai < 2; ++ai)
 #pragma unroll
             for (int m = 0; m < 4; ++m) { float s = ss[ai][m]; s += __shfl_xor(s, 16); s += __shfl_xor(s, 32);
-                if (fq == 0) atomicAdd(rss2 + row0 + ai * 128 + m * 16, s); }
+                if (fq == 0) atomicAdd(rss2 + row0 + ai * 128 + m * 16, s * asc); }
     }
 };
 __device__ __forceinline__ float dpp_shr1(float old, float src) { return __builtin_bit_cast(float, __builtin_amdgcn_update_dpp(__builtin_bit_cast(int, old), __builtin_bit_cast(int, src), 0x111, 0xf, 0xf, false)); }
@@ -334,54 +337,64 @@
 struct EpiConvAct {
     static constexpr bool PERM = true, PERMA = true, AFTER_DRAIN = false;
     bf16* act; float* edge; const float* rss2; const float* c2; const float* convp; const float* cbp; LAS float* X;
-    __device__ __forceinline__ void operator()(AccRef acc, const pg8::Unit& u, int wr, int wc, int fr, int fq) const {
+    __device__ __forceinline__ void operator()(f32x4 (&acc)[2][2][4][2], const pg8::Unit& u, int wr, int wc, int fr_, int fq_) const {
+        int fr = fr_, fq = fq_; asm volatile("" : "+v"(fr), "+v"(fq));
         const int b = batch_of_tile(u.pm), colL = wc * 32 + 8 * fq, colg = u.pn * 256 + colL;
-        f32x4 rs[2];
-#pragma unroll
-        for (int ai = 0; ai < 2; ++ai) { const f32x4 q = *(const f32x4*)(rss2 + u.pm * 256 + 128 * ai + 64 * wr + 4 * fr);
-            rs[ai][0] = rsqrtf(q[0] * (1.0f / D) + EPS); rs[ai][1] = rsqrtf(q[1] * (1.0f / D) + EPS); rs[ai][2] = rsqrtf(q[2] * (1.0f / D) + EPS); rs[ai][3] = rsqrtf(q[3] * (1.0f / D) + EPS); }
+        {   f32x4 rs[2];
+#pragma unroll
+            for (int ai = 0; ai < 2; ++ai) { const f32x4 q = *(const f32x4*)(rss2 + u.pm * 256 + 128 * ai + 64 * wr + 4 * fr);
+                rs[ai][0] = rsqrtf(q[0] * (1.0f / D) + EPS); rs[ai][1] = rsqrtf(q[1] * (1.0f / D) + EPS); rs[ai][2] = rsqrtf(q[2] * (1.0f / D) + EPS); rs[ai][3] = rsqrtf(q[3] * (1.0f / D) + EPS); }
+#pragma unroll
+            for (int bj = 0; bj < 2; ++bj)
+#pragma unroll
+                for (int n = 0; n < 2; ++n) { const f32x4 c2v = *(const f32x4*)(c2 + b * FF2 + colg + 128 * bj + 4 * n);
+#pragma unroll
+                    for (int ai = 0; ai < 2; ++ai)
+#pragma unroll
+                        for (int m = 0; m < 4; ++m) acc[ai][bj][m][n] = acc[ai][bj][m][n] * rs[ai][m] + c2v; } }
 #pragma unroll
         for (int bj = 0; bj < 2; ++bj)
 #pragma unroll
-            for (int n = 0; n < 2; ++n) { const f32x4 c2v = *(const f32x4*)(c2 + b * FF2 + colg + 128 * bj + 4 * n);
+            for (int n = 0; n < 2; ++n)
 #pragma unroll
                 for (int ai = 0; ai < 2; ++ai) { const int rb = 2 * ai + wr;
-                    if (fr == 0)  *(LAS f32x4*)(X + (rb * 2 + 0) * 256 + 128 * bj + colL + 4 * n) = acc[ai][bj][0][n] * rs[ai][0] + c2v;
-                    if (fr == 15) *(LAS f32x4*)(X + (rb * 2 + 1) * 256 + 128 * bj + colL + 4 * n) = acc[ai][bj][3][n] * rs[ai][3] + c2v; } }
+                    if (fr == 0)  *(LAS f32x4*)(X + (rb * 2 + 0) * 256 + 128 * bj + colL + 4 * n) = acc[ai][bj][0][n];
+                    if (fr == 15) *(LAS f32x4*)(X + (rb * 2 + 1) * 256 + 128 * bj + colL + 4 * n) = acc[ai][bj][3][n]; }
         asm volatile("s_waitcnt lgkmcnt(0)" ::: "memory"); __builtin_amdgcn_s_barrier(); asm volatile("" ::: "memory");
 #pragma unroll
-        for (int ai = 0; ai < 2; ++ai) { const int rb = 2 * ai + wr;
-#pragma unroll
-            for (int n = 0; n < 2; ++n) {
-                f32x4 cv[2][4];
+        for (int n = 0; n < 2; ++n) {
+#pragma unroll
+            for (int ai = 0; ai < 2; ++ai) { const int rb = 2 * ai + wr;
+                f32x4 sg[4];
 #pragma unroll
                 for (int bj = 0; bj < 2; ++bj) { const int col = colg + 128 * bj + 4 * n;
-                    const f32x4 c2v = *(const f32x4*)(c2 + b * FF2 + col);
+                    asm volatile("" ::: "memory");
                     const f32x4 w0 = *(const f32x4*)(convp + col), w1 = *(const f32x4*)(convp + FF2 + col), w2 = *(const f32x4*)(convp + 2 * FF2 + col), cb = *(const f32x4*)(cbp + col);
-                    f32x4 U[4];
-#pragma unroll
-                    for (int m = 0; m < 4; ++m) U[m] = acc[ai][bj][m][n] * rs[ai][m] + c2v;
                     const f32x4 zero = {0.f, 0.f, 0.f, 0.f};
                     const f32x4 above = rb > 0 ? *(const LAS f32x4*)(X + ((rb - 1) * 2 + 1) * 256 + 128 * bj + colL + 4 * n) : zero;
                     const f32x4 below = rb < 3 ? *(const LAS f32x4*)(X + ((rb + 1) * 2 + 0) * 256 + 128 * bj + colL + 4 * n) : zero;
+                    const f32x4 U0 = acc[ai][bj][0][n], U1 = acc[ai][bj][1][n], U2 = acc[ai][bj][2][n], U3 = acc[ai][bj][3][n];
                     f32x4 up0, dn3;
 #pragma unroll
-                    for (int e = 0; e < 4; ++e) { up0[e] = dpp_shr1(above[e], U[3][e]); dn3[e] = dpp_shl1(below[e], U[0][e]); }
-                    cv[bj][0] = w0 * up0 + w1 * U[0] + w2 * U[1] + cb;
-                    cv[bj][1] = w0 * U[0] + w1 * U[1] + w2 * U[2] + cb;
-                    cv[bj][2] = w0 * U[1] + w1 * U[2] + w2 * U[3] + cb;
-                    cv[bj][3] = w0 * U[2] + w1 * U[3] + w2 * dn3 + cb;
-                    if (rb == 0 && fr == 0) { float* ep = edge + ((size_t)u.pm * 4 + 0) * FF2 + col; *(f32x4*)ep = U[0]; *(f32x4*)(ep + FF2) = U[1]; }
-                    if (rb == 3 && fr == 15) { float* ep = edge + ((size_t)u.pm * 4 + 2) * FF2 + col; *(f32x4*)ep = U[2]; *(f32x4*)(ep + FF2) = U[3]; }
-                }
-#pragma unroll
-                for (int m = 0; m < 4; ++m) {
-                    const int tr = 128 * ai + 64 * wr + 4 * fr + m;
-                    f32x4 av;
-#pragma unroll
-                    for (int e = 0; e < 4; ++e) { const float g = cv[0][m][e]; av[e] = g * __builtin_amdgcn_rcpf(1.0f + __builtin_amdgcn_exp2f(g * -1.4426950408889634f)) * cv[1][m][e]; }
-                    v2u w; w.x = cvt_pk(av[0], av[1]); w.y = cvt_pk(av[2], av[3]);
-                    if (tr != 0 && tr != 255) *(v2u*)(act + (size_t)(u.pm * 256 + tr) * FF + u.pn * 128 + colL + 4 * n) = w;
+                    for (int e = 0; e < 4; ++e) { up0[e] = dpp_shr1(above[e], U3[e]); dn3[e] = dpp_shl1(below[e], U0[e]); }
+                    if (rb == 0 && fr == 0) { float* ep = edge + ((size_t)u.pm * 4 + 0) * FF2 + col; *(f32x4*)ep = U0; *(f32x4*)(ep + FF2) = U1; }
+                    if (rb == 3 && fr == 15) { float* ep = edge + ((size_t)u.pm * 4 + 2) * FF2 + col; *(f32x4*)ep = U2; *(f32x4*)(ep + FF2) = U3; }
+                    f32x4 cv[4];
+                    cv[0] = w0 * up0 + w1 * U0 + w2 * U1 + cb;
+                    cv[1] = w0 * U0 + w1 * U1 + w2 * U2 + cb;
+                    cv[2] = w0 * U1 + w1 * U2 + w2 * U3 + cb;
+                    cv[3] = w0 * U2 + w1 * U3 + w2 * dn3 + cb;
+                    if (bj == 0) {
+#pragma unroll
+                        for (int m = 0; m < 4; ++m)
+#pragma unroll
+                            for (int e = 0; e < 4; ++e) { const float g = cv[m][e]; sg[m][e] = g * __builtin_amdgcn_rcpf(1.0f + __builtin_amdgcn_exp2f(g * -1.4426950408889634f)); }
+                    } else {
+#pragma unroll
+                        for (int m = 0; m < 4; ++m) { const int tr = 128 * ai + 64 * wr + 4 * fr + m; const f32x4 av = sg[m] * cv[m];
+                            v2u w; w.x = cvt_pk(av[0], av[1]); w.y = cvt_pk(av[2], av[3]);
+                            if (tr != 0 && tr != 255) *(v2u*)(act + (size_t)(u.pm * 256 + tr) * FF + u.pn * 128 + colL + 4 * n) = w; }
+                    }
                 }
             }
         }
@@ -421,7 +434,7 @@
         *(v4u*)(WT + (size_t)(drow0 + n) * ldt + kd0 + 8 * c) = o; }
     LDS_WAIT(); asm volatile("" ::: "memory");
 }
-__device__ __forceinline__ void gemv10_item(const float* W, int ldw, int k0, int n, LAS float* sb, float* dst, int dstride, int dcol) {
+__device__ __forceinline__ void gemv10_item(const float* W, int ldw, int k0, int n, LAS float* sb, float* dst, int dstride, int dcol, float asc) {
     float acc[NBATCH];
 #pragma unroll
     for (int b = 0; b < NBATCH; ++b) acc[b] = 0.f;
@@ -434,13 +447,43 @@
         acc[8] += w * s2[0]; acc[9] += w * s2[1];
     }
 #pragma unroll
-    for (int b = 0; b < NBATCH; ++b) atomicAdd(dst + (size_t)b * dstride + dcol, acc[b]);
+    for (int b = 0; b < NBATCH; ++b) atomicAdd(dst + (size_t)b * dstride + dcol, acc[b] * asc);
     LDS_WAIT(); asm volatile("" ::: "memory");
+}
+
+
+template <int HW> __device__ __forceinline__ void pool_group(const bf16* PROJ, bf16* CAT, int pbase, int T, int t0, int ch) {
+    constexpr int NL = 2 * HW + 3;
+    v4u x[NL];
+#pragma unroll
+    for (int i = 0; i < NL; ++i) { const int s = t0 - HW + i; const v4u z = {0u, 0u, 0u, 0u}; x[i] = (s >= 0 && s < T) ? *(const v4u*)(PROJ + (size_t)(pbase + s) * INW + 3 * ATTW + 8 * ch) : z; }
+    float S[8];
+#pragma unroll
+    for (int c = 0; c < 8; ++c) S[c] = 0.f;
+#define POOL_ADD(sgn, VV) do { S[0] += sgn bflo((VV).x); S[1] += sgn bfhi((VV).x); S[2] += sgn bflo((VV).y); S[3] += sgn bfhi((VV).y); S[4] += sgn bflo((VV).z); S[5] += sgn bfhi((VV).z); S[6] += sgn bflo((VV).w); S[7] += sgn bfhi((VV).w); } while (0)
+#pragma unroll
+    for (int i = 0; i < 2 * HW; ++i) POOL_ADD(+, x[i]);
+#pragma unroll
+    for (int k = 0; k < 4; ++k) {
+        if (k > 0) { POOL_ADD(-, x[k - 1]); POOL_ADD(+, x[k - 1 + 2 * HW]); }
+        const int t = t0 + k; const float ic = 1.0f / (float)(min(t + HW, T) - max(t - HW, 0)); const v4u w = x[HW + k];
+        v4u ow; ow.x = pk2(S[0] * ic - bflo(w.x), S[1] * ic - bfhi(w.x)); ow.y = pk2(S[2] * ic - bflo(w.y), S[3] * ic - bfhi(w.y));
+        ow.z = pk2(S[4] * ic - bflo(w.z), S[5] * ic - bfhi(w.z)); ow.w = pk2(S[6] * ic - bflo(w.w), S[7] * ic - bfhi(w.w));
+        *(v4u*)(CAT + (size_t)(pbase + t) * D + ATTW + 8 * ch) = ow;
+    }
+#undef POOL_ADD
 }
 
 struct Args { const float* in[19]; float* out; unsigned char* ws; int ph_lo, ph_hi, row0, nrows; };
 enum { I_XP = 0, I_XS, I_CP, I_CS, I_WADA, I_BADA, I_N1G, I_N2G, I_WIN, I_QNG, I_KNG, I_RPB, I_WPOOL, I_PSCALE, I_WOUT, I_WUP, I_CONVW, I_CONVB, I_WDOWN };
 constexpr int N_PHASES = 8;
+#ifndef PROBE_MASK
+#define PROBE_MASK 0
+#endif
+#ifndef PROBE_N
+#define PROBE_N 0
+#endif
+#define PROBE_REPS(k) ((((PROBE_MASK) >> (k)) & 1) ? (PROBE_N) : 0)
 #ifndef MK_ONE_LAUNCH
 #define MK_ONE_LAUNCH 1
 #endif
@@ -449,7 +492,8 @@
     extern __shared__ __attribute__((aligned(16))) unsigned char lds_raw[];
     LAS unsigned char* lds = (LAS unsigned char*)lds_raw;
     volatile LAS unsigned* MISC = (volatile LAS unsigned*)(lds + MISC_OFF);
-    const int tid = threadIdx.x, lane = tid & 63, wave = __builtin_amdgcn_readfirstlane(tid >> 6);
+    const int wave = __builtin_amdgcn_readfirstlane((int)threadIdx.x >> 6);
+#define LANE_SETUP() int tid_ = threadIdx.x; asm volatile("" : "+v"(tid_)); const int tid = tid_, lane = tid & 63; (void)lane
     const int G = gridDim.x; const int bx = blockIdx.x; const int vcu = (G % 8 == 0) ? (bx % 8) * (G / 8) + bx / 8 : bx;
     const int gw = vcu * NWAVES + wave, NGW = G * NWAVES;
     unsigned char* ws = a.ws;
@@ -462,7 +506,7 @@
     bf16* PROJ = (bf16*)(dob + DO_PROJ); bf16* XG2 = (bf16*)(dob + DO_XG2); float* EDGE = (float*)(dob + DO_EDGE);
     const float* b_ada = a.in[I_BADA];
 
-    for (int u = tid; u < (LDS_BYTES - LDSCTL_OFF) / 4; u += NWAVES * 64) ((LAS unsigned*)(lds + LDSCTL_OFF))[u] = 0u;
+    for (int u = threadIdx.x; u < (LDS_BYTES - LDSCTL_OFF) / 4; u += NWAVES * 64) ((LAS unsigned*)(lds + LDSCTL_OFF))[u] = 0u;
     __syncthreads();
     const bool one_launch = (a.ph_lo == 0 && a.ph_hi == N_PHASES);
     XcdBarrier bar; bar.bar = ctl + CW_BAR; bar.x = 0; bar.st = nullptr;
@@ -470,7 +514,9 @@
 #define IN(k) (a.ph_lo <= (k) && (k) < a.ph_hi)
 #define SEAM(k) do { if (IN(k) && IN((k) + 1)) xcd_barrier(bar); } while (0)
 
+    for (int rep = 0; rep <= PROBE_REPS(0); ++rep) { const float asc = rep ? 0.f : 1.f; (void)asc;
     if (IN(0)) {
+        LANE_SETUP();
         LAS float* scr = (LAS float*)(lds + RING_OFF + wave * 16384);
         constexpr int I0 = 16 * 64, I1 = I0 + 8 * 32, I2 = I1 + 16 * 176, I3 = I2, I4 = I3 + 16 * 96, I5 = I4 + 4 * 16 * 16, I6 = I5 + 88;
         for (int it = gw; it < I6; it += NGW) {
@@ -482,7 +528,7 @@
 #pragma unroll
                 for (int b = 0; b < NBATCH; ++b) { const float c = b < 8 ? a.in[I_CP][b * D + k] : a.in[I_CS][(b - 8) * D + k]; scr[lane * 12 + b] = silu_f(c); }
                 LDS_WAIT(); asm volatile("" ::: "memory");
-                gemv10_item(a.in[I_WADA], MODW, 64 * kc, 64 * nc + lane, scr, macc, MODW, 64 * nc + lane);
+                gemv10_item(a.in[I_WADA], MODW, 64 * kc, 64 * nc + lane, scr, macc, MODW, 64 * nc + lane, asc);
             }
             else if (it < I5) {
                 const int r = it - I4, g = r / 256, cb = (r / 16) % 16, nb = r % 16, n = 64 * nb + lane;
@@ -502,16 +548,19 @@
                 convp[pc] = a.in[I_CONVW][n]; convp[FF2 + pc] = a.in[I_CONVW][FF2 + n]; convp[2 * FF2 + pc] = a.in[I_CONVW][2 * FF2 + n]; cbp[pc] = a.in[I_CONVB][n]; }
         }
     }
+    if (rep < PROBE_REPS(0)) xcd_barrier(bar); }
     SEAM(0);
 
+    for (int rep = 0; rep <= PROBE_REPS(1); ++rep) { const float asc = rep ? 0.f : 1.f; (void)asc;
     if (IN(1)) {
+        LANE_SETUP();
         LAS float* scr = (LAS float*)(lds + RING_OFF + wave * 16384);
         for (int it = gw; it < 16 * 88; it += NGW) {
             const int kc = it / 88, nc = it % 88, k = 64 * kc + lane;
 #pragma unroll
             for (int b = 0; b < NBATCH; ++b) scr[lane * 12 + b] = modv(macc, b_ada, b, 3 * D + k);
             LDS_WAIT(); asm volatile("" ::: "memory");
-            gemv10_item(a.in[I_WUP], FF2, 64 * kc, 64 * nc + lane, scr, c2acc, FF2, permcol(64 * nc) + lane);
+            gemv10_item(a.in[I_WUP], FF2, 64 * kc, 64 * nc + lane, scr, c2acc, FF2, permcol(64 * nc) + lane, asc);
         }
         for (int r0 = gw * 16; r0 < MT; r0 += NGW * 16) {
             const int b = batch_of_row(r0);
@@ -530,22 +579,27 @@
             }
         }
     }
+    if (rep < PROBE_REPS(1)) xcd_barrier(bar); }
     SEAM(1);
 
+    for (int rep = 0; rep <= PROBE_REPS(2); ++rep) { const float asc = rep ? 0.f : 1.f; (void)asc;
     if (IN(2)) {
         pg8::Gemm g{H1, WinT, MT, INW, D}; pg8::StaticOrder S; S.init(MT, INW, G, bx);
-        EpiProj E{PROJ, hss};
+        EpiProj E{PROJ, hss, asc};
         pg8::gemm_phase<EpiProj, pg8::StaticOrder, PG8_ALIGN, PG8_SP2>(lds + RING_OFF, g, S, E);
     }
+    if (rep < PROBE_REPS(2)) xcd_barrier(bar); }
     SEAM(2);
 
+    for (int rep = 0; rep <= PROBE_REPS(3); ++rep) { const float asc = rep ? 0.f : 1.f; (void)asc;
     if (IN(3)) {
+        LANE_SETUP();
         typedef short bf16x8 __attribute__((ext_vector_type(8)));
         typedef short s16x4 __attribute__((ext_vector_type(4)));
         LAS float* tbl = (LAS float*)(lds + BIAS_OFF);
         LAS float* rkr = (LAS float*)(lds + RK_OFF);
         const int fq = lane >> 4, l15 = lane & 15, tq = l15 >> 2, tp = lane & 3;
-        const int pr = wave >> 2, j = wave & 3, cb0 = j < 2 ? 0 : 1;
+        const int j = wave & 3, cb0 = j < 2 ? 0 : 1;
         for (int task = vcu; task < 256; task += G) {
             int b, h, r0, rows;
             if (task < 128) { b = task >> 4; h = (task >> 1) & 7; r0 = (task & 1) * 16; rows = 32; }
@@ -559,115 +613,115 @@
               for (int cbk = 0; cbk < 3; ++cbk)
 #pragma unroll
                   for (int e = 0; e < 4; ++e) { const int kc = 16 * (cb0 + cbk) + 4 * fq + e; dco[cbk][e] = (kc >= cs && kc < cs + 16) ? (kc - qc + 15) : 31; } }
+            const int koff0 = l15 * 128 + 16 * (fq ^ (l15 & 7)), koff1 = l15 * 128 + 16 * ((fq ^ (l15 & 7)) ^ 4);
             int voff[4];
 #pragma unroll
             for (int db = 0; db < 4; ++db) voff[db] = (4 * fq + tq) * 128 + 16 * ((2 * db + (tp >> 1)) ^ (4 * (fq & 1) + tq)) + 8 * (tp & 1);
-#define STAGE_VROW(kr) do { const int kr_ = (kr); const int slot_ = kr_ & 15; const int tc_ = 8 * wave + (lane >> 3), c16_ = (lane & 7) ^ (tc_ & 7); \
-                const bf16* src_ = PROJ + (size_t)(base + kr_ * 64 + tc_) * INW + 2 * ATTW + h * 64 + 8 * c16_; \
-                __builtin_amdgcn_global_load_lds((const unsigned*)src_, (LAS unsigned*)(lds + RING_OFF + slot_ * 8192 + wave * 1024), 16, 0, 0); \
-                if (wave == 0) rkr[slot_ * 64 + lane] = rsqrtf(hss[(size_t)(8 + h) * MT + base + kr_ * 64 + lane] * (1.0f / 64.0f) + EPS) * 1.4426950408889634f; } while (0)
-            int staged_hi;
-            { const int lo0 = min(max(r0 - 4, 0), rows - 8), hi0 = min(max(r0 + 1 - 4, 0), rows - 8) + 7;
-              for (int kr = lo0; kr <= hi0; ++kr) STAGE_VROW(kr);
-              staged_hi = hi0; }
+#define STAGE_ROW(kr) do { const int kr_ = (kr); const int slot_ = kr_ % 9; const int tc_ = 8 * wave + (lane >> 3), c16_ = (lane & 7) ^ (tc_ & 7); \
+                const bf16* src_ = PROJ + (size_t)(base + kr_ * 64 + tc_) * INW + ATTW + h * 64 + 8 * c16_; \
+                __builtin_amdgcn_global_load_lds((const unsigned*)src_, (LAS unsigned*)(lds + KRING_OFF + slot_ * 8192 + wave * 1024), 16, 0, 0); \
+                __builtin_amdgcn_global_load_lds((const unsigned*)(src_ + ATTW), (LAS unsigned*)(lds + VRING_OFF + slot_ * 8192 + wave * 1024), 16, 0, 0); \
+                if (wave == 4) rkr[slot_ * 64 + lane] = rsqrtf(hss[(size_t)(8 + h) * MT + base + kr_ * 64 + lane] * (1.0f / 64.0f) + EPS) * 1.4426950408889634f; } while (0)
+            { const int lo0 = min(max(r0 - 4, 0), rows - 8);
+              for (int kr = lo0; kr < lo0 + 8; ++kr) STAGE_ROW(kr); }
+            const int pu0 = 2 * task;
 #pragma unroll 1
-            for (int p = 0; p < 8; ++p) {
+            for (int st = 0; st < 16; ++st) {
                 VM_WAIT(); LDS_WAIT(); __syncthreads();
-                if (p < 7) { const int hin = min(max(r0 + 2 * p + 3 - 4, 0), rows - 8) + 7; for (int kr = staged_hi + 1; kr <= hin; ++kr) STAGE_VROW(kr); staged_hi = max(staged_hi, hin); }
-                const int r = r0 + 2 * p + pr, rs = min(max(r - 4, 0), rows - 8), dr0 = rs - r + 7;
-                const int qrow = base + r * 64 + 16 * j + l15;
-                bf16x8 qf[2];
-                { const float rqs = rsqrtf(hss[(size_t)h * MT + qrow] * (1.0f / 64.0f) + EPS) * 0.125f;
-#pragma unroll
-                  for (int ks = 0; ks < 2; ++ks) { const int d0 = 32 * ks + 8 * fq;
-                      const v4u w = *(const v4u*)(PROJ + (size_t)qrow * INW + h * 64 + d0);
-                      const f32x4 g0 = *(const f32x4*)(a.in[I_QNG] + d0) * *(const f32x4*)(a.in[I_KNG] + d0) * rqs, g1 = *(const f32x4*)(a.in[I_QNG] + d0 + 4) * *(const f32x4*)(a.in[I_KNG] + d0 + 4) * rqs;
-                      v4u o; o.x = pk2(bflo(w.x) * g0[0], bfhi(w.x) * g0[1]); o.y = pk2(bflo(w.y) * g0[2], bfhi(w.y) * g0[3]); o.z = pk2(bflo(w.z) * g1[0], bfhi(w.z) * g1[1]); o.w = pk2(bflo(w.w) * g1[2], bfhi(w.w) * g1[3]);
-                      qf[ks] = __builtin_bit_cast(bf16x8, o); } }
-                f32x4 sc[24]; float mx = -3e38f;
-#pragma unroll
-                for (int i = 0; i < 8; ++i)
-#pragma unroll
-                    for (int cbk = 0; cbk < 3; ++cbk) {
-                        const int tok = base + (rs + i) * 64 + 16 * (cb0 + cbk) + l15;
-                        const bf16* kp = PROJ + (size_t)tok * INW + ATTW + h * 64 + 8 * fq;
-                        const bf16x8 k0 = *(const bf16x8*)kp, k1 = *(const bf16x8*)(kp + 32);
-                        f32x4 c = {0.f, 0.f, 0.f, 0.f};
-                        c = __builtin_amdgcn_mfma_f32_16x16x32_bf16(k0, qf[0], c, 0, 0, 0);
-                        c = __builtin_amdgcn_mfma_f32_16x16x32_bf16(k1, qf[1], c, 0, 0, 0);
-                        const f32x4 rk = *(const LAS f32x4*)(rkr + ((rs + i) & 15) * 64 + 16 * (cb0 + cbk) + 4 * fq);
+                const int r = r0 + st, rs = min(max(r - 4, 0), rows - 8);
+                if (st < 15) { const int rsn = min(max(r + 1 - 4, 0), rows - 8); if (rsn != rs) STAGE_ROW(rsn + 7); }
+                if (wave < 4) {
+                    const int dr0 = rs - r + 7;
+                    const int qrow = base + r * 64 + 16 * j + l15;
+                    bf16x8 qf[2];
+                    { const float rqs = rsqrtf(hss[(size_t)h * MT + qrow] * (1.0f / 64.0f) + EPS) * 0.125f;
+#pragma unroll
+                      for (int ks = 0; ks < 2; ++ks) { const int d0 = 32 * ks + 8 * fq;
+                          const v4u w = *(const v4u*)(PROJ + (size_t)qrow * INW + h * 64 + d0);
+                          const f32x4 g0 = *(const f32x4*)(a.in[I_QNG] + d0) * *(const f32x4*)(a.in[I_KNG] + d0) * rqs, g1 = *(const f32x4*)(a.in[I_QNG] + d0 + 4) * *(const f32x4*)(a.in[I_KNG] + d0 + 4) * rqs;
+                          v4u o; o.x = pk2(bflo(w.x) * g0[0], bfhi(w.x) * g0[1]); o.y = pk2(bflo(w.y) * g0[2], bfhi(w.y) * g0[3]); o.z = pk2(bflo(w.z) * g1[0], bfhi(w.z) * g1[1]); o.w = pk2(bflo(w.w) * g1[2], bfhi(w.w) * g1[3]);
+                          qf[ks] = __builtin_bit_cast(bf16x8, o); } }
+                    f32x4 sc[24]; float mx = -3e38f;
+#pragma unroll
+                    for (int i = 0; i < 8; ++i) {
+                        const int slot = (rs + i) % 9;
+                        const LAS unsigned char* kb_ = lds + KRING_OFF + slot * 8192 + cb0 * 2048;
+                        const LAS float* rkb = rkr + slot * 64 + 16 * cb0 + 4 * fq;
                         const LAS float* tb = tbl + (dr0 + i) * 32;
-                        f32x4 s; s[0] = c[0] * rk[0] + tb[dco[cbk][0]]; s[1] = c[1] * rk[1] + tb[dco[cbk][1]]; s[2] = c[2] * rk[2] + tb[dco[cbk][2]]; s[3] = c[3] * rk[3] + tb[dco[cbk][3]];
-                        sc[3 * i + cbk] = s; mx = fmaxf(fmaxf(mx, fmaxf(s[0], s[1])), fmaxf(s[2], s[3]));
+#pragma unroll
+                        for (int cbk = 0; cbk < 3; ++cbk) {
+                            const bf16x8 k0 = *(const LAS bf16x8*)(kb_ + cbk * 2048 + koff0), k1 = *(const LAS bf16x8*)(kb_ + cbk * 2048 + koff1);
+                            f32x4 c = {0.f, 0.f, 0.f, 0.f};
+                            c = __builtin_amdgcn_mfma_f32_16x16x32_bf16(k0, qf[0], c, 0, 0, 0);
+                            c = __builtin_amdgcn_mfma_f32_16x16x32_bf16(k1, qf[1], c, 0, 0, 0);
+                            const f32x4 rk = *(const LAS f32x4*)(rkb + 16 * cbk);
+                            f32x4 s; s[0] = c[0] * rk[0] + tb[dco[cbk][0]]; s[1] = c[1] * rk[1] + tb[dco[cbk][1]]; s[2] = c[2] * rk[2] + tb[dco[cbk][2]]; s[3] = c[3] * rk[3] + tb[dco[cbk][3]];
+                            sc[3 * i + cbk] = s; mx = fmaxf(fmaxf(mx, fmaxf(s[0], s[1])), fmaxf(s[2], s[3]));
+                        }
                     }
-                mx = fmaxf(mx, __shfl_xor(mx, 16)); mx = fmaxf(mx, __shfl_xor(mx, 32));
-                float lsum = 0.f;
-#pragma unroll
-                for (int kb = 0; kb < 24; ++kb) { f32x4 e; e[0] = __builtin_amdgcn_exp2f(sc[kb][0] - mx); e[1] = __builtin_amdgcn_exp2f(sc[kb][1] - mx); e[2] = __builtin_amdgcn_exp2f(sc[kb][2] - mx); e[3] = __builtin_amdgcn_exp2f(sc[kb][3] - mx);
-                    sc[kb] = e; lsum += (e[0] + e[1]) + (e[2] + e[3]); }
-                lsum += __shfl_xor(lsum, 16); lsum += __shfl_xor(lsum, 32);
-                f32x4 oacc[4];
-#pragma unroll
-                for (int db = 0; db < 4; ++db) oacc[db] = (f32x4){0.f, 0.f, 0.f, 0.f};
-#pragma unroll
-                for (int t = 0; t < 12; ++t) {
-                    const int kbA = 2 * t, kbB = 2 * t + 1, iA = kbA / 3, cA = kbA % 3, iB = kbB / 3, cB = kbB % 3;
-                    v4u pw; pw.x = cvt_pk(sc[kbA][0], sc[kbA][1]); pw.y = cvt_pk(sc[kbA][2], sc[kbA][3]); pw.z = cvt_pk(sc[kbB][0], sc[kbB][1]); pw.w = cvt_pk(sc[kbB][2], sc[kbB][3]);
-                    const bf16x8 pf = __builtin_bit_cast(bf16x8, pw);
-                    const LAS unsigned char* vA = lds + RING_OFF + ((rs + iA) & 15) * 8192 + (cb0 + cA) * 2048, * vB = lds + RING_OFF + ((rs + iB) & 15) * 8192 + (cb0 + cB) * 2048;
-#pragma unroll
-                    for (int db = 0; db < 4; ++db) {
-                        const s16x4 va = __builtin_bit_cast(s16x4, __builtin_amdgcn_ds_read_tr16_b64_v4i16((LAS s16x4*)(vA + voff[db])));
-                        const s16x4 vb = __builtin_bit_cast(s16x4, __builtin_amdgcn_ds_read_tr16_b64_v4i16((LAS s16x4*)(vB + voff[db])));
-                        bf16x8 vf; vf[0] = va[0]; vf[1] = va[1]; vf[2] = va[2]; vf[3] = va[3]; vf[4] = vb[0]; vf[5] = vb[1]; vf[6] = vb[2]; vf[7] = vb[3];
-                        oacc[db] = __builtin_amdgcn_mfma_f32_16x16x32_bf16(vf, pf, oacc[db], 0, 0, 0);
+                    mx = fmaxf(mx, __shfl_xor(mx, 16)); mx = fmaxf(mx, __shfl_xor(mx, 32));
+                    float lsum = 0.f;
+#pragma unroll
+                    for (int kb = 0; kb < 24; ++kb) { f32x4 e; e[0] = __builtin_amdgcn_exp2f(sc[kb][0] - mx); e[1] = __builtin_amdgcn_exp2f(sc[kb][1] - mx); e[2] = __builtin_amdgcn_exp2f(sc[kb][2] - mx); e[3] = __builtin_amdgcn_exp2f(sc[kb][3] - mx);
+                        sc[kb] = e; lsum += (e[0] + e[1]) + (e[2] + e[3]); }
+                    lsum += __shfl_xor(lsum, 16); lsum += __shfl_xor(lsum, 32);
+                    f32x4 oacc[4];
+#pragma unroll
+                    for (int db = 0; db < 4; ++db) oacc[db] = (f32x4){0.f, 0.f, 0.f, 0.f};
+#pragma unroll
+                    for (int t = 0; t < 12; ++t) {
+                        const int kbA = 2 * t, kbB = 2 * t + 1, iA = kbA / 3, cA = kbA % 3, iB = kbB / 3, cB = kbB % 3;
+                        v4u pw; pw.x = cvt_pk(sc[kbA][0], sc[kbA][1]); pw.y = cvt_pk(sc[kbA][2], sc[kbA][3]); pw.z = cvt_pk(sc[kbB][0], sc[kbB][1]); pw.w = cvt_pk(sc[kbB][2], sc[kbB][3]);
+                        const bf16x8 pf = __builtin_bit_cast(bf16x8, pw);
+                        const LAS unsigned char* vA = lds + VRING_OFF + ((rs + iA) % 9) * 8192 + (cb0 + cA) * 2048, * vB = lds + VRING_OFF + ((rs + iB) % 9) * 8192 + (cb0 + cB) * 2048;
+#pragma unroll
+                        for (int db = 0; db < 4; ++db) {
+                            const s16x4 va = __builtin_bit_cast(s16x4, __builtin_amdgcn_ds_read_tr16_b64_v4i16((LAS s16x4*)(vA + voff[db])));
+                            const s16x4 vb = __builtin_bit_cast(s16x4, __builtin_amdgcn_ds_read_tr16_b64_v4i16((LAS s16x4*)(vB + voff[db])));
+                            bf16x8 vf; vf[0] = va[0]; vf[1] = va[1]; vf[2] = va[2]; vf[3] = va[3]; vf[4] = vb[0]; vf[5] = vb[1]; vf[6] = vb[2]; vf[7] = vb[3];
+                            oacc[db] = __builtin_amdgcn_mfma_f32_16x16x32_bf16(vf, pf, oacc[db], 0, 0, 0);
+                        }
                     }
+                    const float il = 1.0f / lsum;
+#pragma unroll
+                    for (int db = 0; db < 4; ++db) { v2u w; w.x = cvt_pk(oacc[db][0] * il, oacc[db][1] * il); w.y = cvt_pk(oacc[db][2] * il, oacc[db][3] * il);
+                        *(v2u*)(CAT + (size_t)qrow * D + h * 64 + 16 * db + 4 * fq) = w; }
+                } else if ((st & 1) == 0) {
+                    const int it = st >> 1, g = wave - 4, pu = pu0 + (it >> 2), tg = 4 * (it & 3) + (lane >> 4), ch = 16 * g + (lane & 15);
+                    int pb, prr, prows;
+                    if (pu < 256) { pb = pu >> 5; prr = pu & 31; prows = 32; } else { pb = 8 + ((pu - 256) >> 7); prr = (pu - 256) & 127; prows = 128; }
+                    const int pbase = pb < 8 ? pb * 2048 : NPR + (pb - 8) * 8192, T = prows * 64, t0 = prr * 64 + 4 * tg;
+                    if (g == 0) pool_group<1>(PROJ, CAT, pbase, T, t0, ch); else if (g == 1) pool_group<2>(PROJ, CAT, pbase, T, t0, ch);
+                    else if (g == 2) pool_group<4>(PROJ, CAT, pbase, T, t0, ch); else pool_group<8>(PROJ, CAT, pbase, T, t0, ch);
                 }
-                const float il = 1.0f / lsum;
-#pragma unroll
-                for (int db = 0; db < 4; ++db) { v2u w; w.x = cvt_pk(oacc[db][0] * il, oacc[db][1] * il); w.y = cvt_pk(oacc[db][2] * il, oacc[db][3] * il);
-                    *(v2u*)(CAT + (size_t)qrow * D + h * 64 + 16 * db + 4 * fq) = w; }
-            }
-#undef STAGE_VROW
-        }
-        for (int u = vcu; u < 512; u += G) {
-            int b, r, rows;
-            if (u < 256) { b = u >> 5; r = u & 31; rows = 32; } else { b = 8 + ((u - 256) >> 7); r = (u - 256) & 127; rows = 128; }
-            const int base = b < 8 ? b * 2048 : NPR + (b - 8) * 8192, T = rows * 64;
-#pragma unroll 1
-            for (int k = 0; k < 8; ++k) {
-                const int idx = tid + 512 * k, tl = idx >> 6, ch = idx & 63, g = ch >> 4, hw = 1 << g;
-                const int t = r * 64 + tl, lo = max(t - hw, 0), hi = min(t + hw, T);
-                float sacc[8];
-#pragma unroll
-                for (int i = 0; i < 8; ++i) sacc[i] = 0.f;
-                for (int s = lo; s < hi; ++s) { const v4u w = *(const v4u*)(PROJ + (size_t)(base + s) * INW + 3 * ATTW + 8 * ch);
-                    sacc[0] += bflo(w.x); sacc[1] += bfhi(w.x); sacc[2] += bflo(w.y); sacc[3] += bfhi(w.y); sacc[4] += bflo(w.z); sacc[5] += bfhi(w.z); sacc[6] += bflo(w.w); sacc[7] += bfhi(w.w); }
-                const float ic = 1.0f / (float)(hi - lo);
-                const v4u w = *(const v4u*)(PROJ + (size_t)(base + t) * INW + 3 * ATTW + 8 * ch);
-                v4u ow; ow.x = pk2(sacc[0] * ic - bflo(w.x), sacc[1] * ic - bfhi(w.x)); ow.y = pk2(sacc[2] * ic - bflo(w.y), sacc[3] * ic - bfhi(w.y));
-                ow.z = pk2(sacc[4] * ic - bflo(w.z), sacc[5] * ic - bfhi(w.z)); ow.w = pk2(sacc[6] * ic - bflo(w.w), sacc[7] * ic - bfhi(w.w));
-                *(v4u*)(CAT + (size_t)(base + t) * D + ATTW + 8 * ch) = ow;
-            }
-        }
-    }
+            }
+#undef STAGE_ROW
+        }
+    }
+    if (rep < PROBE_REPS(3)) xcd_barrier(bar); }
     SEAM(3);
 
+    for (int rep = 0; rep <= PROBE_REPS(4); ++rep) { const float asc = rep ? 0.f : 1.f; (void)asc;
     if (IN(4)) {
         pg8::Gemm g{CAT, WoT, MT, D, D}; pg8::StaticOrder S; S.init(MT, D, G, bx);
-        EpiOut E{a.in[I_XP], a.in[I_XS], MIXB, XG2, rss2, macc, b_ada, a.in[I_N2G]};
+        EpiOut E{a.in[I_XP], a.in[I_XS], MIXB, XG2, rss2, macc, b_ada, a.in[I_N2G], asc};
         pg8::gemm_phase<EpiOut, pg8::StaticOrder, PG8_ALIGN, PG8_SP2>(lds + RING_OFF, g, S, E);
     }
+    if (rep < PROBE_REPS(4)) xcd_barrier(bar); }
     SEAM(4);
 
+    for (int rep = 0; rep <= PROBE_REPS(5); ++rep) { const float asc = rep ? 0.f : 1.f; (void)asc;
     if (IN(5)) {
         pg8::Gemm g{XG2, WupT, MT, FF2, D}; pg8::StaticOrder S; S.init(MT, FF2, G, bx);
         EpiConvAct E{ACT, EDGE, rss2, c2acc, convp, cbp, (LAS float*)(lds + XCH_OFF)};
         pg8::gemm_phase<EpiConvAct, pg8::StaticOrder, PG8_ALIGN, PG8_SP2>(lds + RING_OFF, g, S, E);
     }
+    if (rep < PROBE_REPS(5)) xcd_barrier(bar); }
     SEAM(5);
 
+    for (int rep = 0; rep <= PROBE_REPS(6); ++rep) { const float asc = rep ? 0.f : 1.f; (void)asc;
     if (IN(6)) {
+        LANE_SETUP();
         LAS float* scr = (LAS float*)(lds + RING_OFF + wave * 16384);
         for (int it = gw; it < 44 * 32; it += NGW) { const int kb = it / 32, nb = it % 32; transpose_item(a.in[I_WDOWN], D, 64 * kb, 32 * nb, WdT, FF, 32 * nb, 64 * kb, scr, lane); }
         for (int idx = vcu * 512 + tid; idx < 256 * (FF / 8); idx += G * 512) {
@@ -696,13 +750,16 @@
             *(v4u*)(ACT + (size_t)row * FF + f) = ow;
         }
     }
+    if (rep < PROBE_REPS(6)) xcd_barrier(bar); }
     SEAM(6);
 
+    for (int rep = 0; rep <= PROBE_REPS(7); ++rep) { const float asc = rep ? 0.f : 1.f; (void)asc;
     if (IN(7)) {
         pg8::Gemm g{ACT, WdT, MT, D, FF}; pg8::StaticOrder S; S.init(MT, D, G, bx);
         EpiDown E{a.in[I_XP], a.in[I_XS], MIXB, a.out, macc, b_ada};
         pg8::gemm_phase<EpiDown, pg8::StaticOrder, PG8_ALIGN, PG8_SP2>(lds + RING_OFF, g, S, E);
     }
+    if (rep < PROBE_REPS(7)) xcd_barrier(bar); }
 #undef IN
 #undef SEAM
 }
```

New measurement: 1.092 ms. 10.3% less time.
